# Optimization experiments

Measured on AMD Instinct MI355X. Metric: run time of the kernel, lower is better.

The kernel has to match this reference:

```python
"""One inference step of a hybrid flow-matching backbone: DEPTH layers with shared weights, two request groups.

Group (i), context pass: x_prompt (BATCH, SEQ, D_MODEL) are context tokens. They are modulated by the learned vector
c_ctx (D_MODEL,) and read only context tokens.
Group (ii), denoising step: x_sample (DEC_BATCH, DEC_SEQ, D_MODEL) are latent tokens on a grid with GRID_W columns
(row = t // GRID_W, col = t % GRID_W). They are modulated by c (DEC_BATCH, D_MODEL) and read their latent neighbours
plus the cached per-layer context tensors of PAST_LEN context tokens.

Each layer has two sub-layers, each with sandwich RMSNorm and adaLN modulation:
  1. A parallel-branch token mixer: A = 2-D neighbourhood attention, B = differential attention,
     C = bidirectional chunkwise retention, D = bidirectional RG-LRU. The branches are merged by per-channel
     sigmoid gates and followed by one output projection.
  2. A squared-ReLU MLP.

Cache / state inputs (P = PAST_LEN):
  cache_na_k, cache_na_v        : (DEC_BATCH, DEPTH, NA_HEADS, P, NA_DH)
  cache_diff_k                  : (DEC_BATCH, DEPTH, 2, DIFF_HEADS, P, DIFF_DH)   [k1|k2 components, no position]
  cache_diff_v                  : (DEC_BATCH, DEPTH, DIFF_HEADS, P, 2*DIFF_DH)
  state_ret_fwd, state_ret_bwd  : (DEC_BATCH, DEPTH, RET_HEADS, RET_DH, RET_DH)
  state_lru_fwd, state_lru_bwd  : (DEC_BATCH, DEPTH, LRU_WIDTH)

Returns the tuple
  (y_prompt (BATCH, SEQ, D_MODEL), y_sample (DEC_BATCH, DEC_SEQ, D_MODEL),
   new_na_k, new_na_v, new_diff_k, new_diff_v, new_ret_fwd, new_ret_bwd, new_lru_fwd, new_lru_bwd).
The new_* arrays use the layouts above, with BATCH leading and SEQ context tokens in place of P.
"""
import math
import jax, jax.numpy as jnp
from jax import lax
import numpy as np

D_MODEL = 1024
BATCH = 32
SEQ = 256
DEPTH = 4
DEC_BATCH = 4
DEC_SEQ = 2048
PAST_LEN = 512

GRID_W = 64
NA_HEADS = 8
NA_DH = 64
NA_ROWS = 8
NA_COLS = 16
NA_QCOL_BLOCK = 16
NA_KCOL_BLOCK = 32
DIFF_HEADS = 4
DIFF_DH = 64
RET_HEADS = 8
RET_DH = 64
RET_CHUNK = 128
LRU_WIDTH = 512
LRU_BLOCKS = 8
LRU_CONV = 4
LRU_C = 8.0
N_BRANCH = 4
BRANCH_W = 512
D_FF = 4 * D_MODEL
ROPE_BASE = 10000.0
QUERY_BLOCK = 128
EPS = 1e-6
NEG_INF = -1e30

NA_W = NA_HEADS * NA_DH
DIFF_QK_W = 2 * DIFF_HEADS * DIFF_DH
DIFF_V_W = DIFF_HEADS * 2 * DIFF_DH
RET_W = RET_HEADS * RET_DH
IN_WIDTHS = (NA_W, NA_W, NA_W, DIFF_QK_W, DIFF_QK_W, DIFF_V_W, RET_W, RET_W, RET_W, RET_W, LRU_WIDTH, LRU_WIDTH, N_BRANCH * D_MODEL)
IN_WIDTH = sum(IN_WIDTHS)


def rmsnorm(x, g):
    xf = x.astype(jnp.float32)
    y = xf * lax.rsqrt(jnp.mean(jnp.square(xf), axis=-1, keepdims=True) + EPS)
    return (y * g.astype(jnp.float32)).astype(x.dtype)


def modulation(cond, ada_w, ada_b):
    m = jax.nn.silu(cond) @ ada_w + ada_b
    return [part[:, None, :] for part in jnp.split(m, 6, axis=-1)]


def split_cols(z):
    outs = []
    start = 0
    for w in IN_WIDTHS:
        outs.append(z[..., start:start + w])
        start += w
    return outs


def split_heads(z, n_heads):
    b, t, _ = z.shape
    return z.reshape(b, t, n_heads, -1).transpose(0, 2, 1, 3)


def merge_heads(z):
    b, h, t, d = z.shape
    return z.transpose(0, 2, 1, 3).reshape(b, t, h * d)


def diff_qk_heads(z):
    b, t, _ = z.shape
    return z.reshape(b, t, 2, DIFF_HEADS, DIFF_DH).transpose(0, 2, 3, 1, 4)


def axial_angles(n, dim):
    t = jnp.arange(n)
    quarter = dim // 4
    inv = ROPE_BASE ** (-jnp.arange(quarter, dtype=jnp.float32) / quarter)
    ang_r = (t // GRID_W).astype(jnp.float32)[:, None] * inv
    ang_c = (t % GRID_W).astype(jnp.float32)[:, None] * inv
    return ang_r, ang_c


def rotate(x, ang):
    x1, x2 = jnp.split(x, 2, axis=-1)
    cos = jnp.cos(ang).astype(x.dtype)
    sin = jnp.sin(ang).astype(x.dtype)
    return jnp.concatenate([x1 * cos - x2 * sin, x2 * cos + x1 * sin], axis=-1)


def axial_rope(x, ang_r, ang_c):
    xr, xc = jnp.split(x, 2, axis=-1)
    return jnp.concatenate([rotate(xr, ang_r), rotate(xc, ang_c)], axis=-1)


def dense_attention(q, k, v):
    b, h, nq, d = q.shape
    nb = nq // QUERY_BLOCK
    scale = d ** -0.5
    qb = q.reshape(b, h, nb, QUERY_BLOCK, d).transpose(2, 0, 1, 3, 4)

    def one_block(qi):
        s = jnp.einsum('bhqd,bhkd->bhqk', qi, k).astype(jnp.float32) * scale
        p = jax.nn.softmax(s, axis=-1).astype(v.dtype)
        return jnp.einsum('bhqk,bhkd->bhqd', p, v)

    o = lax.map(one_block, qb)
    return o.transpose(1, 2, 0, 3, 4).reshape(b, h, nq, d)


def diff_attention(q, k, v, lam):
    b, _, h, nq, d = q.shape
    nb = nq // QUERY_BLOCK
    scale = d ** -0.5
    qb = q.reshape(b, 2, h, nb, QUERY_BLOCK, d).transpose(3, 0, 1, 2, 4, 5)

    def one_block(qi):
        s = jnp.einsum('bchqd,bchkd->bchqk', qi, k).astype(jnp.float32) * scale
        p = jax.nn.softmax(s, axis=-1)
        a = (p[:, 0] - lam * p[:, 1]).astype(v.dtype)
        return jnp.einsum('bhqk,bhkd->bhqd', a, v)

    o = lax.map(one_block, qb)
    return o.transpose(1, 2, 0, 3, 4).reshape(b, h, nq, v.shape[-1])


def neighbourhood_attention(q, k, v, k_ctx, v_ctx, rpb):
    b, h, n, d = q.shape
    rows = n // GRID_W
    kr = min(NA_ROWS, rows)
    ncb = GRID_W // NA_QCOL_BLOCK
    nloc = kr * NA_KCOL_BLOCK
    scale = d ** -0.5
    qcol = np.arange(GRID_W).reshape(ncb, NA_QCOL_BLOCK)
    kc0 = np.clip(np.arange(ncb) * NA_QCOL_BLOCK - NA_COLS // 2, 0, GRID_W - NA_KCOL_BLOCK)
    kcol = kc0[:, None] + np.arange(NA_KCOL_BLOCK)[None, :]
    cstart = np.clip(qcol - NA_COLS // 2, 0, GRID_W - NA_COLS)
    col_ok = jnp.asarray((kcol[:, None, :] >= cstart[:, :, None]) & (kcol[:, None, :] < cstart[:, :, None] + NA_COLS))
    dc_idx = np.clip(kcol[:, None, :] - qcol[:, :, None] + NA_COLS - 1, 0, 2 * NA_COLS - 2)
    bias_cols = rpb[:, :, dc_idx]
    kg = k.reshape(b, h, rows, GRID_W, d)
    vg = v.reshape(b, h, rows, GRID_W, d)
    qg = q.reshape(b, h, rows, ncb, NA_QCOL_BLOCK, d).transpose(2, 0, 1, 3, 4, 5)

    def one_row(args):
        r, qr = args
        rs = jnp.clip(r - kr // 2, 0, rows - kr)
        k_win = lax.dynamic_slice_in_dim(kg, rs, kr, axis=2)[:, :, :, kcol].transpose(0, 1, 3, 2, 4, 5)
        v_win = lax.dynamic_slice_in_dim(vg, rs, kr, axis=2)[:, :, :, kcol].transpose(0, 1, 3, 2, 4, 5)
        dr = rs + jnp.arange(kr) - r + NA_ROWS - 1
        bias = bias_cols[:, dr].transpose(0, 2, 3, 1, 4).astype(jnp.float32)
        s_loc = jnp.einsum('bhjqd,bhjikd->bhjqik', qr, k_win).astype(jnp.float32) * scale + bias
        s_loc = jnp.where(col_ok[:, :, None, :], s_loc, NEG_INF)
        s_ctx = jnp.einsum('bhjqd,bhpd->bhjqp', qr, k_ctx).astype(jnp.float32) * scale
        s = jnp.concatenate([s_loc.reshape(b, h, ncb, NA_QCOL_BLOCK, nloc), s_ctx], axis=-1)
        p = jax.nn.softmax(s, axis=-1).astype(v.dtype)
        o_loc = jnp.einsum('bhjqn,bhjnd->bhjqd', p[..., :nloc], v_win.reshape(b, h, ncb, nloc, d))
        o_ctx = jnp.einsum('bhjqp,bhpd->bhjqd', p[..., nloc:], v_ctx)
        return o_loc + o_ctx

    o = lax.map(one_row, (jnp.arange(rows), qg))
    return o.transpose(1, 2, 0, 3, 4, 5).reshape(b, h, n, d)


def retention_chunkwise(q, k, v, log_g, s0, include_diag):
    b, h, t, _ = q.shape
    dv = v.shape[-1]
    nc = t // RET_CHUNK
    f32 = jnp.float32
    pos = jnp.arange(RET_CHUNK, dtype=f32)
    rel = pos[:, None] - pos[None, :]
    mask = rel >= 0 if include_diag else rel > 0
    lg = log_g.astype(f32)
    dmat = jnp.where(mask, jnp.exp(jnp.where(mask, rel, 0.0) * lg[:, None, None]), 0.0)
    xi = jnp.exp((pos + 1.0) * lg[:, None])[..., None]
    zeta = jnp.exp((RET_CHUNK - 1.0 - pos) * lg[:, None])[..., None]
    g_chunk = jnp.exp(RET_CHUNK * lg)[:, None, None]

    def chunks(z):
        return z.astype(f32).reshape(b, h, nc, RET_CHUNK, -1).transpose(2, 0, 1, 3, 4)

    def step(s, qkv):
        qc, kc, vc = qkv
        inner = jnp.einsum('bhnd,bhmd->bhnm', qc, kc) * dmat
        o = jnp.einsum('bhnm,bhme->bhne', inner, vc) + jnp.einsum('bhnd,bhde->bhne', qc, s) * xi
        s = g_chunk * s + jnp.einsum('bhmd,bhme->bhde', kc * zeta, vc)
        return s, o

    s_fin, o = lax.scan(step, s0.astype(f32), (chunks(q), chunks(k), chunks(v)))
    return o.transpose(1, 2, 0, 3, 4).reshape(b, h, t, dv), s_fin


def retention_bidir(q, k, v, lg_f, lg_b, s_f0, s_b0):
    o_f, s_f = retention_chunkwise(q, k, v, lg_f, s_f0, True)
    o_b, s_b = retention_chunkwise(q[:, :, ::-1], k[:, :, ::-1], v[:, :, ::-1], lg_b, s_b0, False)
    return o_f + o_b[:, :, ::-1], s_f, s_b


def centred_dwconv(x, w, bias):
    ch = x.shape[-1]
    y = lax.conv_general_dilated(x, w[:, None, :].astype(x.dtype), window_strides=(1,),
                                 padding=[((LRU_CONV - 1) // 2, LRU_CONV // 2)],
                                 dimension_numbers=('NWC', 'WIO', 'NWC'), feature_group_count=ch)
    return y + bias


def rglru_gates(x, wa, ba, wx, bx, lam):
    b, t, w = x.shape
    xf = x.astype(jnp.float32)
    xb = xf.reshape(b, t, LRU_BLOCKS, -1)
    r = jax.nn.sigmoid(jnp.einsum('btnd,nde->btne', xb, wa.astype(jnp.float32)).reshape(b, t, w) + ba.astype(jnp.float32))
    i = jax.nn.sigmoid(jnp.einsum('btnd,nde->btne', xb, wx.astype(jnp.float32)).reshape(b, t, w) + bx.astype(jnp.float32))
    log_a = -LRU_C * r * jax.nn.softplus(-lam.astype(jnp.float32))
    a = jnp.exp(log_a)
    u = jnp.sqrt(-jnp.expm1(2.0 * log_a)) * (i * xf)
    return a, u


def linear_scan(a, u, h0):
    u = u.at[:, 0].add(a[:, 0] * h0.astype(jnp.float32))

    def combine(left, right):
        a_l, u_l = left
        a_r, u_r = right
        return a_l * a_r, a_r * u_l + u_r

    _, hs = lax.associative_scan(combine, (a, u), axis=1)
    return hs


def rglru_bidir(x, p_fwd, p_bwd, h_f0, h_b0):
    a, u = rglru_gates(x, *p_fwd)
    h_f = linear_scan(a, u, h_f0)
    a, u = rglru_gates(x[:, ::-1], *p_bwd)
    h_b = linear_scan(a, u, h_b0)
    return h_f + h_b[:, ::-1], h_f[:, -1], h_b[:, -1]


def merge_branches(ys, gate_logits, w_branch, w_out):
    y = jnp.stack(ys, axis=-2)
    proj = jnp.einsum('btkw,kwd->btkd', y, w_branch)
    g = jax.nn.sigmoid(gate_logits.reshape(gate_logits.shape[:-1] + (N_BRANCH, D_MODEL)))
    return jnp.sum(g * proj, axis=-2) @ w_out


def mixer(h, P, l, ctx):
    b, t, _ = h.shape
    (na_q, na_k, na_v, df_q, df_k, df_v, rt_q, rt_k, rt_v, rt_g, lr_x, lr_g, gate_logits) = split_cols(h @ P['w_in'])
    qa, ka, va = split_heads(na_q, NA_HEADS), split_heads(na_k, NA_HEADS), split_heads(na_v, NA_HEADS)
    qb, kb, vb = diff_qk_heads(df_q), diff_qk_heads(df_k), split_heads(df_v, DIFF_HEADS)
    lam_init = 0.8 - 0.6 * math.exp(-0.3 * l)
    lam = (jnp.exp(jnp.sum(P['diff_lq1'].astype(jnp.float32) * P['diff_lk1'].astype(jnp.float32)))
           - jnp.exp(jnp.sum(P['diff_lq2'].astype(jnp.float32) * P['diff_lk2'].astype(jnp.float32))) + lam_init)
    qc = split_heads(rt_q, RET_HEADS)
    kc = split_heads(rt_k, RET_HEADS) * (RET_DH ** -0.5)
    vc = split_heads(rt_v, RET_HEADS)
    lg_f = jnp.log1p(-jnp.exp(P['ret_theta_fwd'].astype(jnp.float32)))
    lg_b = jnp.log1p(-jnp.exp(P['ret_theta_bwd'].astype(jnp.float32)))
    xd = centred_dwconv(lr_x, P['lru_conv_w'], P['lru_conv_b'])
    if ctx is None:
        ya_h = dense_attention(qa, ka, va)
        yb_h = diff_attention(qb, kb, vb, lam)
        s_rf0 = jnp.zeros((b, RET_HEADS, RET_DH, RET_DH), jnp.float32)
        s_rb0 = jnp.zeros((b, RET_HEADS, RET_DH, RET_DH), jnp.float32)
        h_lf0 = jnp.zeros((b, LRU_WIDTH), jnp.float32)
        h_lb0 = jnp.zeros((b, LRU_WIDTH), jnp.float32)
    else:
        (c_na_k, c_na_v, c_df_k, c_df_v, s_rf0, s_rb0, h_lf0, h_lb0) = ctx
        ya_h = neighbourhood_attention(qa, ka, va, c_na_k, c_na_v, P['na_rpb'])
        ang_r, ang_c = axial_angles(t, DIFF_DH)
        qb_rot = axial_rope(qb, ang_r, ang_c)
        kb_rot = axial_rope(kb, ang_r, ang_c)
        yb_h = diff_attention(qb_rot, jnp.concatenate([kb_rot, c_df_k], axis=3),
                              jnp.concatenate([vb, c_df_v], axis=2), lam)
    oc, s_rf, s_rb = retention_bidir(qc, kc, vc, lg_f, lg_b, s_rf0, s_rb0)
    hd, h_lf, h_lb = rglru_bidir(xd, P['lru_fwd'], P['lru_bwd'], h_lf0, h_lb0)
    ya = merge_heads(ya_h)
    yb = merge_heads(rmsnorm(yb_h, P['diff_norm']) * (1.0 - lam_init))
    yc = merge_heads(rmsnorm(oc, P['ret_norm'].reshape(RET_HEADS, 1, RET_DH)).astype(h.dtype)) * jax.nn.silu(rt_g)
    yd = hd.astype(h.dtype) * jax.nn.gelu(lr_g)
    out = merge_branches((ya, yb, yc, yd), gate_logits, P['w_branch'], P['w_out'])
    return out, (ka, va, kb, vb, s_rf, s_rb, h_lf, h_lb)


def trunk_layer(x, cond, P, l, ctx):
    sh1, sc1, g1, sh2, sc2, g2 = modulation(cond, P['ada_w'], P['ada_b'])
    h = rmsnorm(x, P['norm_mix_pre']) * (1.0 + sc1) + sh1
    y, ctx_out = mixer(h, P, l, ctx)
    x = x + g1 * rmsnorm(y, P['norm_mix_post'])
    h = rmsnorm(x, P['norm_ffn_pre']) * (1.0 + sc2) + sh2
    y = jnp.square(jax.nn.relu(h @ P['mlp_w1'])) @ P['mlp_w2']
    x = x + g2 * rmsnorm(y, P['norm_ffn_post'])
    return x, ctx_out


def setup_inputs(seed: int = 0) -> dict:
    key = jax.random.key(seed)
    keys = iter(jax.random.split(key, 64))
    D = D_MODEL

    def nrm(shape, scale=1.0):
        return jax.random.normal(next(keys), shape, jnp.float32) * scale

    def gain(shape):
        return 1.0 + nrm(shape, 0.05)

    def lru_lambda():
        u = jax.random.uniform(next(keys), (DEPTH, LRU_WIDTH), jnp.float32, 0.9, 0.999)
        s = u ** (1.0 / LRU_C)
        return jnp.log(s) - jnp.log1p(-s)

    theta0 = jnp.linspace(math.log(1.0 / 32.0), math.log(1.0 / 512.0), RET_HEADS, dtype=jnp.float32)
    bw = LRU_WIDTH // LRU_BLOCKS
    return {
        'x_prompt': nrm((BATCH, SEQ, D)),
        'x_sample': nrm((DEC_BATCH, DEC_SEQ, D)),
        'cache_na_k': nrm((DEC_BATCH, DEPTH, NA_HEADS, PAST_LEN, NA_DH)),
        'cache_na_v': nrm((DEC_BATCH, DEPTH, NA_HEADS, PAST_LEN, NA_DH)),
        'cache_diff_k': nrm((DEC_BATCH, DEPTH, 2, DIFF_HEADS, PAST_LEN, DIFF_DH)),
        'cache_diff_v': nrm((DEC_BATCH, DEPTH, DIFF_HEADS, PAST_LEN, 2 * DIFF_DH)),
        'state_ret_fwd': nrm((DEC_BATCH, DEPTH, RET_HEADS, RET_DH, RET_DH), 0.5),
        'state_ret_bwd': nrm((DEC_BATCH, DEPTH, RET_HEADS, RET_DH, RET_DH), 0.5),
        'state_lru_fwd': nrm((DEC_BATCH, DEPTH, LRU_WIDTH), 0.5),
        'state_lru_bwd': nrm((DEC_BATCH, DEPTH, LRU_WIDTH), 0.5),
        'c': nrm((DEC_BATCH, D)),
        'c_ctx': nrm((D,)),
        'ada_w': nrm((DEPTH, D, 6 * D), 0.5 * D ** -0.5),
        'ada_b': nrm((DEPTH, 6 * D), 0.02),
        'norm_mix_pre': gain((DEPTH, D)),
        'norm_mix_post': gain((DEPTH, D)),
        'norm_ffn_pre': gain((DEPTH, D)),
        'norm_ffn_post': gain((DEPTH, D)),
        'w_in': nrm((DEPTH, D, IN_WIDTH), D ** -0.5),
        'na_rpb': nrm((DEPTH, NA_HEADS, 2 * NA_ROWS - 1, 2 * NA_COLS - 1), 0.5),
        'diff_lq1': nrm((DEPTH, DIFF_DH), 0.1),
        'diff_lk1': nrm((DEPTH, DIFF_DH), 0.1),
        'diff_lq2': nrm((DEPTH, DIFF_DH), 0.1),
        'diff_lk2': nrm((DEPTH, DIFF_DH), 0.1),
        'diff_norm': gain((DEPTH, 2 * DIFF_DH)),
        'ret_theta_fwd': theta0 + nrm((DEPTH, RET_HEADS), 0.05),
        'ret_theta_bwd': theta0 + nrm((DEPTH, RET_HEADS), 0.05),
        'ret_norm': gain((DEPTH, RET_W)),
        'lru_conv_w': nrm((DEPTH, LRU_CONV, LRU_WIDTH), LRU_CONV ** -0.5),
        'lru_conv_b': nrm((DEPTH, LRU_WIDTH), 0.02),
        'lru_wa_fwd': nrm((DEPTH, LRU_BLOCKS, bw, bw), bw ** -0.5),
        'lru_ba_fwd': nrm((DEPTH, LRU_WIDTH), 0.02),
        'lru_wx_fwd': nrm((DEPTH, LRU_BLOCKS, bw, bw), bw ** -0.5),
        'lru_bx_fwd': nrm((DEPTH, LRU_WIDTH), 0.02),
        'lru_lam_fwd': lru_lambda(),
        'lru_wa_bwd': nrm((DEPTH, LRU_BLOCKS, bw, bw), bw ** -0.5),
        'lru_ba_bwd': nrm((DEPTH, LRU_WIDTH), 0.02),
        'lru_wx_bwd': nrm((DEPTH, LRU_BLOCKS, bw, bw), bw ** -0.5),
        'lru_bx_bwd': nrm((DEPTH, LRU_WIDTH), 0.02),
        'lru_lam_bwd': lru_lambda(),
        'w_branch': nrm((DEPTH, N_BRANCH, BRANCH_W, D), BRANCH_W ** -0.5),
        'w_out': nrm((DEPTH, D, D), D ** -0.5),
        'mlp_w1': nrm((DEPTH, D, D_FF), D ** -0.5),
        'mlp_w2': nrm((DEPTH, D_FF, D), D_FF ** -0.5),
    }


def reference(x_prompt, x_sample, cache_na_k, cache_na_v, cache_diff_k, cache_diff_v,
              state_ret_fwd, state_ret_bwd, state_lru_fwd, state_lru_bwd, c, c_ctx,
              ada_w, ada_b, norm_mix_pre, norm_mix_post, norm_ffn_pre, norm_ffn_post, w_in, na_rpb,
              diff_lq1, diff_lk1, diff_lq2, diff_lk2, diff_norm, ret_theta_fwd, ret_theta_bwd, ret_norm,
              lru_conv_w, lru_conv_b, lru_wa_fwd, lru_ba_fwd, lru_wx_fwd, lru_bx_fwd, lru_lam_fwd,
              lru_wa_bwd, lru_ba_bwd, lru_wx_bwd, lru_bx_bwd, lru_lam_bwd,
              w_branch, w_out, mlp_w1, mlp_w2):
    y_p = x_prompt
    y_s = x_sample
    ctx_outs = []
    for l in range(DEPTH):
        P = {
            'ada_w': ada_w[l], 'ada_b': ada_b[l],
            'norm_mix_pre': norm_mix_pre[l], 'norm_mix_post': norm_mix_post[l],
            'norm_ffn_pre': norm_ffn_pre[l], 'norm_ffn_post': norm_ffn_post[l],
            'w_in': w_in[l], 'na_rpb': na_rpb[l],
            'diff_lq1': diff_lq1[l], 'diff_lk1': diff_lk1[l], 'diff_lq2': diff_lq2[l], 'diff_lk2': diff_lk2[l],
            'diff_norm': diff_norm[l],
            'ret_theta_fwd': ret_theta_fwd[l], 'ret_theta_bwd': ret_theta_bwd[l], 'ret_norm': ret_norm[l],
            'lru_conv_w': lru_conv_w[l], 'lru_conv_b': lru_conv_b[l],
            'lru_fwd': (lru_wa_fwd[l], lru_ba_fwd[l], lru_wx_fwd[l], lru_bx_fwd[l], lru_lam_fwd[l]),
            'lru_bwd': (lru_wa_bwd[l], lru_ba_bwd[l], lru_wx_bwd[l], lru_bx_bwd[l], lru_lam_bwd[l]),
            'w_branch': w_branch[l], 'w_out': w_out[l],
            'mlp_w1': mlp_w1[l], 'mlp_w2': mlp_w2[l],
        }
        y_p, ctx_l = trunk_layer(y_p, c_ctx[None, :], P, l, None)
        ctx_outs.append(ctx_l)
        cached = (cache_na_k[:, l], cache_na_v[:, l], cache_diff_k[:, l], cache_diff_v[:, l],
                  state_ret_fwd[:, l], state_ret_bwd[:, l], state_lru_fwd[:, l], state_lru_bwd[:, l])
        y_s, _ = trunk_layer(y_s, c, P, l, cached)
    new_na_k = jnp.stack([o[0] for o in ctx_outs], axis=1)
    new_na_v = jnp.stack([o[1] for o in ctx_outs], axis=1)
    new_diff_k = jnp.stack([o[2] for o in ctx_outs], axis=1)
    new_diff_v = jnp.stack([o[3] for o in ctx_outs], axis=1)
    new_ret_fwd = jnp.stack([o[4] for o in ctx_outs], axis=1)
    new_ret_bwd = jnp.stack([o[5] for o in ctx_outs], axis=1)
    new_lru_fwd = jnp.stack([o[6] for o in ctx_outs], axis=1)
    new_lru_bwd = jnp.stack([o[7] for o in ctx_outs], axis=1)
    return (y_p, y_s, new_na_k, new_na_v, new_diff_k, new_diff_v, new_ret_fwd, new_ret_bwd, new_lru_fwd, new_lru_bwd)
```

## Files before the change

kernel.hip:

```cpp
#include <hip/hip_runtime.h>
#include <hip/hip_cooperative_groups.h>
#include <cstdio>
namespace cg = cooperative_groups;

#ifndef ONE_LAUNCH
#define ONE_LAUNCH 1
#endif

typedef unsigned short bf16_t;
using bf16x8 = __attribute__((ext_vector_type(8))) short;
using bf16x4 = __attribute__((ext_vector_type(4))) short;
using f32x4 = __attribute__((ext_vector_type(4))) float;
using u32x4 = __attribute__((ext_vector_type(4))) unsigned;
#define DI __device__ __forceinline__
#define MFMA16(a, b, c) __builtin_amdgcn_mfma_f32_16x16x32_bf16((a), (b), (c), 0, 0, 0)

struct P {
  const float* in[44];
  float* out;
  char* ws;
};

constexpr int D = 1024, NCTX = 8192;
constexpr int ZLD = 4160;
constexpr int ZC_NAQ = 0, ZC_NAK = 512, ZC_DFQ = 1024, ZC_DFK = 1536, ZC_RTQ = 2048, ZC_RTK = 2560, ZC_RTG = 3072,
              ZC_LRX = 3584;
constexpr int LDT = 72;

constexpr size_t WS_WIN = 0;
constexpr size_t WS_WBR = WS_WIN + (size_t)10240 * 1024 * 2;
constexpr size_t WS_WOUT = WS_WBR + (size_t)1024 * 2048 * 2;
constexpr size_t WS_W1 = WS_WOUT + (size_t)1024 * 1024 * 2;
constexpr size_t WS_W2 = WS_W1 + (size_t)4096 * 1024 * 2;
constexpr size_t WS_WLRU = WS_W2 + (size_t)4096 * 1024 * 2;
constexpr size_t WS_CKNA = WS_WLRU + (size_t)32 * 4096 * 2;
constexpr size_t WS_CVNA = WS_CKNA + (size_t)4 * 262144 * 2;
constexpr size_t WS_CKDF = WS_CVNA + (size_t)4 * 262144 * 2;
constexpr size_t WS_CVDF = WS_CKDF + (size_t)4 * 262144 * 2;
constexpr size_t WS_MOD = WS_CVDF + (size_t)4 * 262144 * 2;
constexpr size_t WS_H = WS_MOD + (size_t)4 * 5 * 6144 * 4;
constexpr size_t WS_Y4 = WS_H + (size_t)16384 * 1024 * 2;
constexpr size_t WS_VTNA = WS_Y4 + (size_t)16384 * 2048 * 2;
constexpr size_t WS_VTDF = WS_VTNA + (size_t)16384 * 512 * 2;
constexpr size_t WS_VTRT = WS_VTDF + (size_t)16384 * 512 * 2;
constexpr size_t WS_KTRT = WS_VTRT + (size_t)16384 * 512 * 2;
constexpr size_t WS_Z = WS_KTRT + (size_t)8192 * 512 * 2;
constexpr size_t WS_GF = WS_Z + (size_t)16384 * ZLD * 2;
constexpr size_t WS_Y = WS_Z;
constexpr size_t WS_U = WS_Z + (size_t)16384 * 1024 * 4;
constexpr size_t WS_LA = WS_GF + (size_t)16384 * 4096 * 2;
constexpr size_t WS_LU = WS_LA + (size_t)2 * 16384 * 512 * 2;
constexpr size_t WS_HF = WS_LU + (size_t)2 * 16384 * 512 * 2;
constexpr size_t WS_LG = WS_HF + (size_t)16384 * 512 * 2;
constexpr size_t WS_BAR = WS_LG + (size_t)16384 * 512 * 2;
constexpr size_t WS_END = WS_BAR + 16384;

constexpr size_t O_NAK = 16777216, O_NAV = 33554432, O_DFK = 50331648, O_DFV = 67108864, O_RF = 83886080,
                 O_RB = 88080384, O_LF = 92274688, O_LB = 92340224;
constexpr int VT_LAT = 4194304;

constexpr int SMEM_BYTES = 59392;

DI int otid() {
  int t = threadIdx.x;
  asm volatile("" : "+v"(t));
  return t;
}
typedef __bf16 hwbf2 __attribute__((ext_vector_type(2)));
typedef float f32v2 __attribute__((ext_vector_type(2)));
using u32x2 = __attribute__((ext_vector_type(2))) unsigned;
DI unsigned pk2(float a, float b) {
  f32v2 v = {a, b};
  return __builtin_bit_cast(unsigned, __builtin_convertvector(v, hwbf2));
}
DI bf16_t f2bf(float x) { return (bf16_t)(pk2(x, 0.f) & 0xffffu); }
DI float bf2f(bf16_t b) { return __uint_as_float(((unsigned)b) << 16); }
DI float bfs2f(short b) { return __uint_as_float(((unsigned)(unsigned short)b) << 16); }
DI float wave_sum(float v) {
#pragma unroll
  for (int o = 32; o > 0; o >>= 1) v += __shfl_xor(v, o);
  return v;
}
DI float sigmoidf_(float x) { return 1.f / (1.f + __expf(-x)); }
DI float gelu_tanh(float x) {
  float u = 0.7978845608028654f * (x + 0.044715f * x * x * x);
  return 0.5f * x * (1.f + tanhf(u));
}
DI bf16x8 pack8(const f32x4& a, const f32x4& b) {
  u32x4 r = {pk2(a[0], a[1]), pk2(a[2], a[3]), pk2(b[0], b[1]), pk2(b[2], b[3])};
  return __builtin_bit_cast(bf16x8, r);
}
DI bf16x4 pack4(float a, float b, float c, float d) {
  u32x2 r = {pk2(a, b), pk2(c, d)};
  return __builtin_bit_cast(bf16x4, r);
}

template <int NI>
DI void gemm_mainloop(const bf16_t* __restrict__ A, int lda, const bf16_t* __restrict__ Bt, int ldb, int K, int row0,
                      int col0, bf16_t* sA, bf16_t* sB, f32x4 (&acc)[4][NI]) {
  const int tid = otid(), lane = tid & 63, wid = tid >> 6;
  const int wm = wid >> 1, wn = wid & 1, fr = lane & 15, fq = lane >> 4;
  const bf16_t* Ag = A + (size_t)row0 * lda;
  const bf16_t* Bg = Bt + (size_t)col0 * ldb;
  u32x4 ra[4], rb[NI];
#pragma unroll
  for (int i = 0; i < 4; ++i) {
    int id = tid + i * 256, r = id >> 3, c = (id & 7) * 8;
    ra[i] = *(const u32x4*)(Ag + (size_t)r * lda + c);
  }
#pragma unroll
  for (int i = 0; i < NI; ++i) {
    int id = tid + i * 256, r = id >> 3, c = (id & 7) * 8;
    rb[i] = *(const u32x4*)(Bg + (size_t)r * ldb + c);
  }
#pragma unroll
  for (int i = 0; i < 4; ++i) {
    int id = tid + i * 256, r = id >> 3, c = (id & 7) * 8;
    *(u32x4*)(sA + r * LDT + c) = ra[i];
  }
#pragma unroll
  for (int i = 0; i < NI; ++i) {
    int id = tid + i * 256, r = id >> 3, c = (id & 7) * 8;
    *(u32x4*)(sB + r * LDT + c) = rb[i];
  }
  __syncthreads();
  for (int k0 = 0; k0 < K; k0 += 64) {
    const bool more = (k0 + 64) < K;
    if (more) {
#pragma unroll
      for (int i = 0; i < 4; ++i) {
        int id = tid + i * 256, r = id >> 3, c = (id & 7) * 8;
        ra[i] = *(const u32x4*)(Ag + (size_t)r * lda + k0 + 64 + c);
      }
#pragma unroll
      for (int i = 0; i < NI; ++i) {
        int id = tid + i * 256, r = id >> 3, c = (id & 7) * 8;
        rb[i] = *(const u32x4*)(Bg + (size_t)r * ldb + k0 + 64 + c);
      }
    }
#pragma unroll
    for (int ks = 0; ks < 2; ++ks) {
      bf16x8 af[4], bfr[NI];
#pragma unroll
      for (int mi = 0; mi < 4; ++mi) af[mi] = *(const bf16x8*)(sA + (wm * 64 + mi * 16 + fr) * LDT + ks * 32 + fq * 8);
#pragma unroll
      for (int ni = 0; ni < NI; ++ni) bfr[ni] = *(const bf16x8*)(sB + (wn * NI * 16 + ni * 16 + fr) * LDT + ks * 32 + fq * 8);
#pragma unroll
      for (int mi = 0; mi < 4; ++mi)
#pragma unroll
        for (int ni = 0; ni < NI; ++ni) acc[mi][ni] = MFMA16(af[mi], bfr[ni], acc[mi][ni]);
    }
    __syncthreads();
    if (more) {
#pragma unroll
      for (int i = 0; i < 4; ++i) {
        int id = tid + i * 256, r = id >> 3, c = (id & 7) * 8;
        *(u32x4*)(sA + r * LDT + c) = ra[i];
      }
#pragma unroll
      for (int i = 0; i < NI; ++i) {
        int id = tid + i * 256, r = id >> 3, c = (id & 7) * 8;
        *(u32x4*)(sB + r * LDT + c) = rb[i];
      }
      __syncthreads();
    }
  }
}

DI void zero_acc(f32x4 (&acc)[4][4]) {
#pragma unroll
  for (int mi = 0; mi < 4; ++mi)
#pragma unroll
    for (int ni = 0; ni < 4; ++ni) acc[mi][ni] = f32x4{0.f, 0.f, 0.f, 0.f};
}
DI void tile_of(int id, int ntn, int& tm, int& tn) {
  int band = id / (16 * ntn), rem = id % (16 * ntn);
  tm = band * 16 + (rem & 15);
  tn = rem >> 4;
}

DI void epi_in(const P& p, int l, int row0, int col0, f32x4 (&acc)[4][4]) {
  const int tid_ = otid(), lane = tid_ & 63, wid = tid_ >> 6, wm = wid >> 1, wn = wid & 1, fr = lane & 15, fq = lane >> 4;
  const int seg = col0 >> 9;
  const bool ctx = row0 < NCTX;
  bf16_t* Z = (bf16_t*)(p.ws + WS_Z);
  const int rbase = row0 + wm * 64;
  const int cseg0 = (col0 & 511) + wn * 64;

  if (!ctx && (seg == 3 || seg == 4)) {
    const float inv = powf(10000.f, -(float)fr * (1.f / 16.f));
#pragma unroll
    for (int mi = 0; mi < 4; ++mi)
#pragma unroll
      for (int i = 0; i < 4; ++i) {
        int r = rbase + mi * 16 + fq * 4 + i;
        int t = (r - NCTX) & 2047;
        float gr = (float)(t >> 6), gc = (float)(t & 63);
        float sr, cr, sc, cc;
        sincosf(gr * inv, &sr, &cr);
        sincosf(gc * inv, &sc, &cc);
        float a0 = acc[mi][0][i], a1 = acc[mi][1][i], a2 = acc[mi][2][i], a3 = acc[mi][3][i];
        acc[mi][0][i] = a0 * cr - a1 * sr;
        acc[mi][1][i] = a1 * cr + a0 * sr;
        acc[mi][2][i] = a2 * cc - a3 * sc;
        acc[mi][3][i] = a3 * cc + a2 * sc;
      }
  }

  int zc = -1, tf = 0;
  bf16_t* VT = nullptr;
  switch (seg) {
    case 0: zc = ZC_NAQ; break;
    case 1: zc = ZC_NAK; break;
    case 2: VT = (bf16_t*)(p.ws + WS_VTNA); break;
    case 3: zc = ZC_DFQ; break;
    case 4: zc = ZC_DFK; break;
    case 5: VT = (bf16_t*)(p.ws + WS_VTDF); break;
    case 6: zc = ZC_RTQ; break;
    case 7: zc = ZC_RTK; tf = 4; break;
    case 8: VT = (bf16_t*)(p.ws + WS_VTRT); break;
    case 9: zc = ZC_RTG; tf = 1; break;
    case 10: zc = ZC_LRX; break;
    case 11: break;
    default: break;
  }
  if (seg >= 12) {
    bf16_t* GF = (bf16_t*)(p.ws + WS_GF);
    const int k = (seg - 12) >> 1, tn = ((col0 - 6144) & 1023) >> 7, tm = row0 >> 7;
    bf16_t* dst = GF + ((((size_t)k * 128 + tm) * 8 + tn) * 256 + tid_) * 64;
#pragma unroll
    for (int mi = 0; mi < 4; ++mi)
#pragma unroll
      for (int ni = 0; ni < 4; ++ni)
        *(bf16x4*)(dst + (mi * 4 + ni) * 4) = pack4(sigmoidf_(acc[mi][ni][0]), sigmoidf_(acc[mi][ni][1]), sigmoidf_(acc[mi][ni][2]), sigmoidf_(acc[mi][ni][3]));
    return;
  }

  if (zc >= 0) {
#pragma unroll
    for (int mi = 0; mi < 4; ++mi)
#pragma unroll
      for (int ni = 0; ni < 4; ++ni)
#pragma unroll
        for (int i = 0; i < 4; ++i) {
          int r = rbase + mi * 16 + fq * 4 + i;
          int c = cseg0 + ni * 16 + fr;
          float v = acc[mi][ni][i];
          if (tf == 1) v = v * sigmoidf_(v);
          else if (tf == 2) v = gelu_tanh(v);
          else if (tf == 3) v = sigmoidf_(v);
          else if (tf == 4) v = v * 0.125f;
          Z[(size_t)r * ZLD + zc + c] = f2bf(v);
        }
  }
  if (VT != nullptr || (seg == 7 && ctx)) {
    bf16_t* T_ = (seg == 7) ? (bf16_t*)(p.ws + WS_KTRT) : VT;
    const float scl = (seg == 7) ? 0.125f : 1.f;
#pragma unroll
    for (int mi = 0; mi < 4; ++mi)
#pragma unroll
      for (int ni = 0; ni < 4; ++ni) {
        int r0 = rbase + mi * 16 + fq * 4;
        int c = cseg0 + ni * 16 + fr;
        size_t idx;
        if (r0 < NCTX) {
          int b = r0 >> 8, t = r0 & 255;
          idx = ((size_t)(b * 512 + c)) * 256 + t;
        } else {
          int rr = r0 - NCTX, b = rr >> 11, t = rr & 2047;
          idx = (size_t)VT_LAT + ((size_t)(b * 512 + c)) * 2048 + t;
        }
        *(bf16x4*)(T_ + idx) = pack4(acc[mi][ni][0] * scl, acc[mi][ni][1] * scl, acc[mi][ni][2] * scl, acc[mi][ni][3] * scl);
      }
  }
  if (seg == 11) {
    bf16_t* LG = (bf16_t*)(p.ws + WS_LG);
#pragma unroll
    for (int mi = 0; mi < 4; ++mi)
#pragma unroll
      for (int ni = 0; ni < 4; ++ni) {
        int r0 = rbase + mi * 16 + fq * 4;
        int c = cseg0 + ni * 16 + fr;
        size_t idx = ((size_t)(r0 >> 6) * 512 + c) * 64 + (r0 & 63);
        *(bf16x4*)(LG + idx) = pack4(gelu_tanh(acc[mi][ni][0]), gelu_tanh(acc[mi][ni][1]), gelu_tanh(acc[mi][ni][2]), gelu_tanh(acc[mi][ni][3]));
      }
  }
  if (ctx && (seg == 1 || seg == 2 || seg == 4 || seg == 5)) {
    float* out = p.out;
#pragma unroll
    for (int mi = 0; mi < 4; ++mi)
#pragma unroll
      for (int ni = 0; ni < 4; ++ni)
#pragma unroll
        for (int i = 0; i < 4; ++i) {
          int r = rbase + mi * 16 + fq * 4 + i;
          int c = cseg0 + ni * 16 + fr;
          int b = r >> 8, t = r & 255;
          size_t off;
          if (seg == 1 || seg == 2) {
            int h = c >> 6, d = c & 63;
            off = (seg == 1 ? O_NAK : O_NAV) + ((((size_t)(b * 4 + l) * 8 + h) * 256 + t) * 64 + d);
          } else if (seg == 4) {
            int comp = c >> 8, h = (c >> 6) & 3, d = c & 63;
            off = O_DFK + (((((size_t)(b * 4 + l) * 2 + comp) * 4 + h) * 256 + t) * 64 + d);
          } else {
            int h = c >> 7, d = c & 127;
            off = O_DFV + ((((size_t)(b * 4 + l) * 4 + h) * 256 + t) * 128 + d);
          }
          out[off] = acc[mi][ni][i];
        }
  }
}

DI void phase_gin(const P& p, int l, char* smem) {
  bf16_t* sA = (bf16_t*)smem;
  bf16_t* sB = sA + 128 * LDT;
  const bf16_t* A = (const bf16_t*)(p.ws + WS_H);
  const bf16_t* Bt = (const bf16_t*)(p.ws + WS_WIN);
  const int ntn = 80, total = 128 * ntn;
  for (int id = blockIdx.x; id < total; id += gridDim.x) {
    int tm, tn;
    tile_of(id, ntn, tm, tn);
    f32x4 acc[4][4];
    zero_acc(acc);
    gemm_mainloop<4>(A, 1024, Bt, 1024, 1024, tm * 128, tn * 128, sA, sB, acc);
    epi_in(p, l, tm * 128, tn * 128, acc);
  }
}

DI void phase_merge(const P& p, char* smem) {
  bf16_t* sA = (bf16_t*)smem;
  bf16_t* sB = sA + 128 * LDT;
  const bf16_t* Y4 = (const bf16_t*)(p.ws + WS_Y4);
  const bf16_t* WB = (const bf16_t*)(p.ws + WS_WBR);
  const bf16_t* GF = (const bf16_t*)(p.ws + WS_GF);
  bf16_t* G = (bf16_t*)(p.ws + WS_H);
  const int tid_ = otid(), lane = tid_ & 63, wid = tid_ >> 6, wm = wid >> 1, wn = wid & 1, fr = lane & 15, fq = lane >> 4;
  const int ntn = 16, total = 128 * ntn;
  for (int id = blockIdx.x; id < total; id += gridDim.x) {
    int tm, t64;
    tile_of(id, ntn, tm, t64);
    const int row0 = tm * 128, col0 = t64 * 64;
    f32x4 o[4][2];
#pragma unroll
    for (int mi = 0; mi < 4; ++mi) { o[mi][0] = f32x4{0.f, 0.f, 0.f, 0.f}; o[mi][1] = f32x4{0.f, 0.f, 0.f, 0.f}; }
#pragma unroll 1
    for (int k = 0; k < 4; ++k) {
      const bf16_t* gsrc = GF + ((((size_t)k * 128 + tm) * 8 + (t64 >> 1)) * 256 + (wm * 2 + (t64 & 1)) * 64 + lane) * 64 + wn * 8;
      bf16x8 gq[4];
#pragma unroll
      for (int mi = 0; mi < 4; ++mi) gq[mi] = *(const bf16x8*)(gsrc + mi * 16);
      f32x4 acc[4][2];
#pragma unroll
      for (int mi = 0; mi < 4; ++mi) { acc[mi][0] = f32x4{0.f, 0.f, 0.f, 0.f}; acc[mi][1] = f32x4{0.f, 0.f, 0.f, 0.f}; }
      gemm_mainloop<2>(Y4 + k * 512, 2048, WB + k * 512, 2048, 512, row0, col0, sA, sB, acc);
#pragma unroll
      for (int mi = 0; mi < 4; ++mi)
#pragma unroll
        for (int nj = 0; nj < 2; ++nj)
#pragma unroll
          for (int i = 0; i < 4; ++i) o[mi][nj][i] += bfs2f(gq[mi][nj * 4 + i]) * acc[mi][nj][i];
    }
#pragma unroll
    for (int mi = 0; mi < 4; ++mi)
#pragma unroll
      for (int nj = 0; nj < 2; ++nj)
#pragma unroll
        for (int i = 0; i < 4; ++i) {
          int r = row0 + wm * 64 + mi * 16 + fq * 4 + i;
          int c = col0 + wn * 32 + nj * 16 + fr;
          G[(size_t)r * 1024 + c] = f2bf(o[mi][nj][i]);
        }
  }
}

template <int MODE>
DI void phase_gemm_plain(const bf16_t* A, int K, const bf16_t* Bt, int N, void* outp, char* smem) {
  bf16_t* sA = (bf16_t*)smem;
  bf16_t* sB = sA + 128 * LDT;
  const int tid_ = otid(), lane = tid_ & 63, wid = tid_ >> 6, wm = wid >> 1, wn = wid & 1, fr = lane & 15, fq = lane >> 4;
  const int ntn = N / 128, total = 128 * ntn;
  for (int id = blockIdx.x; id < total; id += gridDim.x) {
    int tm, tn;
    tile_of(id, ntn, tm, tn);
    const int row0 = tm * 128, col0 = tn * 128;
    f32x4 acc[4][4];
    zero_acc(acc);
    gemm_mainloop<4>(A, K, Bt, K, K, row0, col0, sA, sB, acc);
#pragma unroll
    for (int mi = 0; mi < 4; ++mi)
#pragma unroll
      for (int ni = 0; ni < 4; ++ni)
#pragma unroll
        for (int i = 0; i < 4; ++i) {
          int r = row0 + wm * 64 + mi * 16 + fq * 4 + i;
          int c = col0 + wn * 64 + ni * 16 + fr;
          float v = acc[mi][ni][i];
          if (MODE == 0) {
            ((float*)outp)[(size_t)r * N + c] = v;
          } else {
            v = fmaxf(v, 0.f);
            ((bf16_t*)outp)[(size_t)r * N + c] = f2bf(v * v);
          }
        }
  }
}

DI void phase_mod(const P& p, char* smem) {
  float* ssil = (float*)smem;
  float* red = ssil + 5 * 1024;
  const int tid = otid();
  float* MOD = (float*)(p.ws + WS_MOD);
  for (int idx = tid; idx < 5120; idx += 256) {
    int j = idx >> 10, k = idx & 1023;
    float cv = (j == 0) ? p.in[11][k] : p.in[10][(j - 1) * 1024 + k];
    ssil[idx] = cv / (1.f + expf(-cv));
  }
  __syncthreads();
  const int cl = tid & 63, kg = tid >> 6;
  for (int item = blockIdx.x; item < 384; item += gridDim.x) {
    int l = item / 96, cgp = item % 96;
    int col = cgp * 64 + cl;
    const float* W = p.in[12] + (size_t)l * 1024 * 6144 + col;
    float a0 = 0, a1 = 0, a2 = 0, a3 = 0, a4 = 0;
    for (int k = kg * 256; k < kg * 256 + 256; ++k) {
      float w = W[(size_t)k * 6144];
      a0 += ssil[k] * w;
      a1 += ssil[1024 + k] * w;
      a2 += ssil[2048 + k] * w;
      a3 += ssil[3072 + k] * w;
      a4 += ssil[4096 + k] * w;
    }
    red[(kg * 5 + 0) * 64 + cl] = a0;
    red[(kg * 5 + 1) * 64 + cl] = a1;
    red[(kg * 5 + 2) * 64 + cl] = a2;
    red[(kg * 5 + 3) * 64 + cl] = a3;
    red[(kg * 5 + 4) * 64 + cl] = a4;
    __syncthreads();
    if (kg == 0) {
      float bias = p.in[13][l * 6144 + col];
#pragma unroll
      for (int j = 0; j < 5; ++j) {
        float s = red[(0 * 5 + j) * 64 + cl] + red[(1 * 5 + j) * 64 + cl] + red[(2 * 5 + j) * 64 + cl] + red[(3 * 5 + j) * 64 + cl];
        MOD[(size_t)(l * 5 + j) * 6144 + col] = s + bias;
      }
    }
    __syncthreads();
  }
}

DI void transpose_tile(const float* __restrict__ src, int lds_, bf16_t* __restrict__ dst, int ldd, float* tile) {
  const int tid = otid();
#pragma unroll 4
  for (int i = 0; i < 16; ++i) {
    int idx = tid + i * 256, r = idx >> 6, c = idx & 63;
    tile[r * 65 + c] = src[(size_t)r * lds_ + c];
  }
  __syncthreads();
#pragma unroll 4
  for (int i = 0; i < 16; ++i) {
    int idx = tid + i * 256, c = idx >> 6, r = idx & 63;
    dst[(size_t)c * ldd + r] = f2bf(tile[r * 65 + c]);
  }
  __syncthreads();
}

DI void phase_convert(const P& p, int l, char* smem) {
  float* tile = (float*)smem;
  char* ws = p.ws;
  const int NJ = 6432;
  for (int j = blockIdx.x; j < NJ; j += gridDim.x) {
    int q = j;
    if (q < 2560) {
      int tr = q / 160, tc = q % 160;
      transpose_tile(p.in[18] + (size_t)l * 1024 * 10240 + (size_t)tr * 64 * 10240 + tc * 64, 10240,
                     (bf16_t*)(ws + WS_WIN) + (size_t)tc * 64 * 1024 + tr * 64, 1024, tile);
      continue;
    }
    q -= 2560;
    if (q < 512) {
      int tr = q / 16, tc = q % 16;
      transpose_tile(p.in[40] + (size_t)l * 2048 * 1024 + (size_t)tr * 64 * 1024 + tc * 64, 1024,
                     (bf16_t*)(ws + WS_WBR) + (size_t)tc * 64 * 2048 + tr * 64, 2048, tile);
      continue;
    }
    q -= 512;
    if (q < 256) {
      int tr = q / 16, tc = q % 16;
      transpose_tile(p.in[41] + (size_t)l * 1024 * 1024 + (size_t)tr * 64 * 1024 + tc * 64, 1024,
                     (bf16_t*)(ws + WS_WOUT) + (size_t)tc * 64 * 1024 + tr * 64, 1024, tile);
      continue;
    }
    q -= 256;
    if (q < 1024) {
      int tr = q / 64, tc = q % 64;
      transpose_tile(p.in[42] + (size_t)l * 1024 * 4096 + (size_t)tr * 64 * 4096 + tc * 64, 4096,
                     (bf16_t*)(ws + WS_W1) + (size_t)tc * 64 * 1024 + tr * 64, 1024, tile);
      continue;
    }
    q -= 1024;
    if (q < 1024) {
      int tr = q / 16, tc = q % 16;
      transpose_tile(p.in[43] + (size_t)l * 4096 * 1024 + (size_t)tr * 64 * 1024 + tc * 64, 1024,
                     (bf16_t*)(ws + WS_W2) + (size_t)tc * 64 * 4096 + tr * 64, 4096, tile);
      continue;
    }
    q -= 1024;
    if (q < 32) {
      int type = q >> 3, n = q & 7;
      const float* src = (type == 0 ? p.in[30] : type == 1 ? p.in[32] : type == 2 ? p.in[35] : p.in[37]) + (size_t)(l * 8 + n) * 4096;
      transpose_tile(src, 64, (bf16_t*)(ws + WS_WLRU) + (size_t)(type * 8 + n) * 4096, 64, tile);
      continue;
    }
    q -= 32;
    if (q < 256) {
      int bh = q >> 3, tr = q & 7, b = bh >> 3, h = bh & 7;
      transpose_tile(p.in[3] + ((size_t)((b * 4 + l) * 8 + h)) * 32768 + (size_t)tr * 64 * 64, 64,
                     (bf16_t*)(ws + WS_CVNA) + (size_t)bh * 32768 + tr * 64, 512, tile);
      continue;
    }
    q -= 256;
    if (q < 256) {
      int bh = q >> 4, t2 = q & 15, tr = t2 >> 1, tc = t2 & 1, b = bh >> 2, h = bh & 3;
      transpose_tile(p.in[5] + ((size_t)((b * 4 + l) * 4 + h)) * 65536 + (size_t)tr * 64 * 128 + tc * 64, 128,
                     (bf16_t*)(ws + WS_CVDF) + (size_t)bh * 65536 + (size_t)tc * 64 * 512 + tr * 64, 512, tile);
      continue;
    }
    q -= 256;
    {
      int tensor = q >> 8, b = (q >> 6) & 3, chunk = q & 63;
      const float* src = (tensor == 0 ? p.in[2] : p.in[4]) + (size_t)(b * 4 + l) * 262144 + (size_t)chunk * 4096;
      bf16_t* dst = (bf16_t*)(ws + (tensor == 0 ? WS_CKNA : WS_CKDF)) + (size_t)b * 262144 + (size_t)chunk * 4096;
#pragma unroll
      for (int i = 0; i < 4; ++i) {
        int e = (otid() + i * 256) * 4;
        float4 v = *(const float4*)(src + e);
        *(bf16x4*)(dst + e) = pack4(v.x, v.y, v.z, v.w);
      }
    }
  }
}

DI void phase_row(const P& p, int l, int mode) {
  const int tid_ = otid(), lane = tid_ & 63, wid = tid_ >> 6;
  const float* MOD = (const float*)(p.ws + WS_MOD);
  float* X = p.out;
  bf16_t* H = (bf16_t*)(p.ws + WS_H);
  const float* Y = (const float*)(p.ws + WS_Y);
  const bool from_inputs = (mode == 0 || (mode == 1 && l == 0));
  auto xsrc = [&](int r) -> const float* {
    return from_inputs ? ((r < NCTX) ? (p.in[0] + (size_t)r * D) : (p.in[1] + (size_t)(r - NCTX) * D)) : (X + (size_t)r * D);
  };
  int rb = blockIdx.x;
  if (rb >= 4096) return;
  float4 xn[4], yn[4];
  {
    const int r = rb * 4 + wid;
    const float* xs = xsrc(r);
#pragma unroll
    for (int j = 0; j < 4; ++j) xn[j] = *(const float4*)(xs + j * 256 + lane * 4);
    if (mode != 0) {
#pragma unroll
      for (int j = 0; j < 4; ++j) yn[j] = *(const float4*)(Y + (size_t)r * D + j * 256 + lane * 4);
    }
  }
  for (; rb < 4096; rb += gridDim.x) {
    const int r = rb * 4 + wid;
    const int mi = r < NCTX ? 0 : 1 + ((r - NCTX) >> 11);
    float4 xv[4], yv[4];
#pragma unroll
    for (int j = 0; j < 4; ++j) { xv[j] = xn[j]; yv[j] = yn[j]; }
    {
      const int rbn = (rb + (int)gridDim.x < 4096) ? rb + (int)gridDim.x : rb;
      const int rn = rbn * 4 + wid;
      const float* xs = xsrc(rn);
#pragma unroll
      for (int j = 0; j < 4; ++j) xn[j] = *(const float4*)(xs + j * 256 + lane * 4);
      if (mode != 0) {
#pragma unroll
        for (int j = 0; j < 4; ++j) yn[j] = *(const float4*)(Y + (size_t)rn * D + j * 256 + lane * 4);
      }
    }
    if (mode != 0) {
      float ss = 0.f;
#pragma unroll
      for (int j = 0; j < 4; ++j) ss += yv[j].x * yv[j].x + yv[j].y * yv[j].y + yv[j].z * yv[j].z + yv[j].w * yv[j].w;
      ss = wave_sum(ss);
      const float rs = rsqrtf(ss * (1.f / 1024.f) + 1e-6f);
      const float* gpost = (mode == 1 ? p.in[15] : p.in[17]) + l * D;
      const float* gate = MOD + (size_t)(l * 5 + mi) * 6144 + (mode == 1 ? 2048 : 5120);
#pragma unroll
      for (int j = 0; j < 4; ++j) {
        float4 g = *(const float4*)(gpost + j * 256 + lane * 4);
        float4 gt = *(const float4*)(gate + j * 256 + lane * 4);
        xv[j].x += gt.x * (yv[j].x * rs * g.x);
        xv[j].y += gt.y * (yv[j].y * rs * g.y);
        xv[j].z += gt.z * (yv[j].z * rs * g.z);
        xv[j].w += gt.w * (yv[j].w * rs * g.w);
        *(float4*)(X + (size_t)r * D + j * 256 + lane * 4) = xv[j];
      }
    }
    int ln, off_sh, off_sc;
    const float* gpre;
    if (mode == 0) { ln = 0; gpre = p.in[14]; off_sh = 0; off_sc = 1024; }
    else if (mode == 1) { ln = l; gpre = p.in[16] + l * D; off_sh = 3072; off_sc = 4096; }
    else { ln = l + 1; gpre = p.in[14] + (l + 1) * D; off_sh = 0; off_sc = 1024; }
    if (ln < 4) {
      float ss = 0.f;
#pragma unroll
      for (int j = 0; j < 4; ++j) ss += xv[j].x * xv[j].x + xv[j].y * xv[j].y + xv[j].z * xv[j].z + xv[j].w * xv[j].w;
      ss = wave_sum(ss);
      const float rs = rsqrtf(ss * (1.f / 1024.f) + 1e-6f);
      const float* mrow = MOD + (size_t)(ln * 5 + mi) * 6144;
#pragma unroll
      for (int j = 0; j < 4; ++j) {
        int c = j * 256 + lane * 4;
        float4 g = *(const float4*)(gpre + c);
        float4 sc = *(const float4*)(mrow + off_sc + c);
        float4 sh = *(const float4*)(mrow + off_sh + c);
        *(bf16x4*)(H + (size_t)r * D + c) = pack4(xv[j].x * rs * g.x * (1.f + sc.x) + sh.x, xv[j].y * rs * g.y * (1.f + sc.y) + sh.y,
                                                  xv[j].z * rs * g.z * (1.f + sc.z) + sh.z, xv[j].w * rs * g.w * (1.f + sc.w) + sh.w);
      }
    }
  }
}

constexpr int ATT_BUF = 192 * LDT;
DI void qk_scores(const bf16x8 (&qf)[2], const bf16_t* sK, f32x4 (&S)[4], int fr, int fq) {
#pragma unroll
  for (int s = 0; s < 4; ++s) {
    f32x4 z = {0.f, 0.f, 0.f, 0.f};
#pragma unroll
    for (int ks = 0; ks < 2; ++ks) {
      bf16x8 a = *(const bf16x8*)(sK + (16 * s + fr) * LDT + ks * 32 + fq * 8);
      z = MFMA16(a, qf[ks], z);
    }
    S[s] = z;
  }
}
template <int DV>
DI void pv_step(const bf16x8 (&pb)[2], const bf16_t* sV, f32x4 (&O)[DV / 16], int fr, int fq) {
#pragma unroll
  for (int dt = 0; dt < DV / 16; ++dt) {
#pragma unroll
    for (int s2 = 0; s2 < 2; ++s2) {
      const bf16_t* base = sV + (dt * 16 + fr) * LDT + 32 * s2 + 4 * fq;
      bf16x4 lo = *(const bf16x4*)base;
      bf16x4 hi = *(const bf16x4*)(base + 16);
      bf16x8 a = __builtin_shufflevector(lo, hi, 0, 1, 2, 3, 4, 5, 6, 7);
      O[dt] = MFMA16(a, pb[s2], O[dt]);
    }
  }
}
template <int DV>
DI void softmax_pv(f32x4 (&S)[4], const bf16_t* sV, f32x4 (&O)[DV / 16], float& m, float& lsum, int fr, int fq) {
  float tm = -1e30f;
#pragma unroll
  for (int s = 0; s < 4; ++s)
#pragma unroll
    for (int i = 0; i < 4; ++i) tm = fmaxf(tm, S[s][i]);
  tm = fmaxf(tm, __shfl_xor(tm, 16));
  tm = fmaxf(tm, __shfl_xor(tm, 32));
  const float mn = fmaxf(m, tm);
  const float alpha = __expf(m - mn);
  m = mn;
  float ps = 0.f;
#pragma unroll
  for (int s = 0; s < 4; ++s)
#pragma unroll
    for (int i = 0; i < 4; ++i) {
      float pv = __expf(S[s][i] - mn);
      S[s][i] = pv;
      ps += pv;
    }
  lsum = lsum * alpha + ps;
#pragma unroll
  for (int dt = 0; dt < DV / 16; ++dt) {
    O[dt][0] *= alpha; O[dt][1] *= alpha; O[dt][2] *= alpha; O[dt][3] *= alpha;
  }
  bf16x8 pb[2];
  pb[0] = pack8(S[0], S[1]);
  pb[1] = pack8(S[2], S[3]);
  pv_step<DV>(pb, sV, O, fr, fq);
}
template <int DV, bool SOFTMAX, class TileFn, class ScoreFn>
DI void attn_loop(int ntiles, TileFn&& tile, ScoreFn&& score, const bf16x8 (&qf)[2], f32x4 (&O)[DV / 16], float& m, float& lsum,
                  bf16_t* smem, int tid) {
  const int lane = tid & 63, fr = lane & 15, fq = lane >> 4;
  u32x4 rk[2], rv[DV / 32];
  auto gload = [&](int j) {
    const bf16_t* Kg; const bf16_t* Vg; int ldk, ldv;
    tile(j, Kg, ldk, Vg, ldv);
#pragma unroll
    for (int i = 0; i < 2; ++i) {
      int id = tid + i * 256, r = id >> 3, c = (id & 7) * 8;
      rk[i] = *(const u32x4*)(Kg + (size_t)r * ldk + c);
    }
#pragma unroll
    for (int i = 0; i < DV / 32; ++i) {
      int id = tid + i * 256, r = id >> 3, c = (id & 7) * 8;
      rv[i] = *(const u32x4*)(Vg + (size_t)r * ldv + c);
    }
  };
  auto sstore = [&](int buf) {
    bf16_t* sK = smem + buf * ATT_BUF;
    bf16_t* sV = sK + 64 * LDT;
#pragma unroll
    for (int i = 0; i < 2; ++i) {
      int id = tid + i * 256, r = id >> 3, c = (id & 7) * 8;
      *(u32x4*)(sK + r * LDT + c) = rk[i];
    }
#pragma unroll
    for (int i = 0; i < DV / 32; ++i) {
      int id = tid + i * 256, r = id >> 3, c = (id & 7) * 8;
      *(u32x4*)(sV + r * LDT + c) = rv[i];
    }
  };
  gload(0);
  sstore(0);
  __syncthreads();
  for (int j = 0; j < ntiles; ++j) {
    const int jn = (j + 1 < ntiles) ? j + 1 : j;
    gload(jn);
    const bf16_t* sK = smem + (j & 1) * ATT_BUF;
    const bf16_t* sV = sK + 64 * LDT;
    f32x4 S[4];
    qk_scores(qf, sK, S, fr, fq);
    score(j, S);
    if (SOFTMAX) {
      softmax_pv<DV>(S, sV, O, m, lsum, fr, fq);
    } else {
      bf16x8 pb[2];
      pb[0] = pack8(S[0], S[1]);
      pb[1] = pack8(S[2], S[3]);
      pv_step<DV>(pb, sV, O, fr, fq);
    }
    sstore((j + 1) & 1);
    __syncthreads();
  }
}
DI void scale_scores(f32x4 (&S)[4]) {
#pragma unroll
  for (int s = 0; s < 4; ++s) { S[s][0] *= 0.125f; S[s][1] *= 0.125f; S[s][2] *= 0.125f; S[s][3] *= 0.125f; }
}

DI void dense_item(const P& p, int b, int h, int qb, char* smem) {
  const int tid = otid(), lane = tid & 63, wid = tid >> 6, fr = lane & 15, fq = lane >> 4;
  const bf16_t* Z = (const bf16_t*)(p.ws + WS_Z);
  const bf16_t* VT = (const bf16_t*)(p.ws + WS_VTNA) + (size_t)(b * 512 + h * 64) * 256;
  bf16_t* Y4 = (bf16_t*)(p.ws + WS_Y4);
  const int rowbase = b * 256;
  const int qrow = rowbase + qb * 64 + wid * 16 + fr;
  bf16x8 qf[2];
#pragma unroll
  for (int ks = 0; ks < 2; ++ks) qf[ks] = *(const bf16x8*)(Z + (size_t)qrow * ZLD + ZC_NAQ + h * 64 + ks * 32 + fq * 8);
  f32x4 O[4];
#pragma unroll
  for (int dt = 0; dt < 4; ++dt) O[dt] = f32x4{0.f, 0.f, 0.f, 0.f};
  float m = -1e30f, lsum = 0.f;
  const bf16_t* Kb = Z + (size_t)rowbase * ZLD + ZC_NAK + h * 64;
  attn_loop<64, true>(4,
      [&](int j, const bf16_t*& Kg, int& ldk, const bf16_t*& Vg, int& ldv) { Kg = Kb + (size_t)j * 64 * ZLD; ldk = ZLD; Vg = VT + j * 64; ldv = 256; },
      [&](int, f32x4 (&S)[4]) { scale_scores(S); }, qf, O, m, lsum, (bf16_t*)smem, tid);
  float lt = lsum + __shfl_xor(lsum, 16);
  lt += __shfl_xor(lt, 32);
  const float inv = 1.f / lt;
#pragma unroll
  for (int dt = 0; dt < 4; ++dt)
    *(bf16x4*)(Y4 + (size_t)qrow * 2048 + h * 64 + dt * 16 + fq * 4) = pack4(O[dt][0] * inv, O[dt][1] * inv, O[dt][2] * inv, O[dt][3] * inv);
}

DI void na_item(const P& p, int l, int b, int h, int r, char* smem) {
  float* srpb = (float*)((bf16_t*)smem + 2 * ATT_BUF);
  const int tid = otid(), lane = tid & 63, wid = tid >> 6, fr = lane & 15, fq = lane >> 4;
  const bf16_t* Z = (const bf16_t*)(p.ws + WS_Z);
  const bf16_t* VT = (const bf16_t*)(p.ws + WS_VTNA) + VT_LAT + (size_t)(b * 512 + h * 64) * 2048;
  const bf16_t* CK = (const bf16_t*)(p.ws + WS_CKNA) + (size_t)(b * 8 + h) * 32768;
  const bf16_t* CVT = (const bf16_t*)(p.ws + WS_CVNA) + (size_t)(b * 8 + h) * 32768;
  bf16_t* Y4 = (bf16_t*)(p.ws + WS_Y4);
  for (int i = tid; i < 465; i += 256) srpb[i] = p.in[19][(size_t)(l * 8 + h) * 465 + i];
  const int rowbase = NCTX + b * 2048;
  const int qcol = wid * 16 + fr;
  const int qrow = rowbase + r * 64 + qcol;
  bf16x8 qf[2];
#pragma unroll
  for (int ks = 0; ks < 2; ++ks) qf[ks] = *(const bf16x8*)(Z + (size_t)qrow * ZLD + ZC_NAQ + h * 64 + ks * 32 + fq * 8);
  f32x4 O[4];
#pragma unroll
  for (int dt = 0; dt < 4; ++dt) O[dt] = f32x4{0.f, 0.f, 0.f, 0.f};
  float m = -1e30f, lsum = 0.f;
  int rs = r - 4;
  rs = rs < 0 ? 0 : (rs > 24 ? 24 : rs);
  int cstart = qcol - 8;
  cstart = cstart < 0 ? 0 : (cstart > 48 ? 48 : cstart);
  const bf16_t* Kb = Z + (size_t)rowbase * ZLD + ZC_NAK + h * 64;
  attn_loop<64, true>(16,
      [&](int j, const bf16_t*& Kg, int& ldk, const bf16_t*& Vg, int& ldv) {
        if (j < 8) { Kg = Kb + (size_t)(rs + j) * 64 * ZLD; ldk = ZLD; Vg = VT + (rs + j) * 64; ldv = 2048; }
        else { Kg = CK + (size_t)(j - 8) * 64 * 64; ldk = 64; Vg = CVT + (j - 8) * 64; ldv = 512; }
      },
      [&](int j, f32x4 (&S)[4]) {
        if (j < 8) {
          const int dr = rs + j - r + 7;
#pragma unroll
          for (int s = 0; s < 4; ++s)
#pragma unroll
            for (int i = 0; i < 4; ++i) {
              int kcol = s * 16 + fq * 4 + i;
              bool ok = (kcol >= cstart) && (kcol < cstart + 16);
              int dc = kcol - qcol + 15;
              dc = dc < 0 ? 0 : (dc > 30 ? 30 : dc);
              float bias = srpb[dr * 31 + dc];
              S[s][i] = ok ? (S[s][i] * 0.125f + bias) : -1e30f;
            }
        } else {
          scale_scores(S);
        }
      },
      qf, O, m, lsum, (bf16_t*)smem, tid);
  float lt = lsum + __shfl_xor(lsum, 16);
  lt += __shfl_xor(lt, 32);
  const float inv = 1.f / lt;
#pragma unroll
  for (int dt = 0; dt < 4; ++dt)
    *(bf16x4*)(Y4 + (size_t)qrow * 2048 + h * 64 + dt * 16 + fq * 4) = pack4(O[dt][0] * inv, O[dt][1] * inv, O[dt][2] * inv, O[dt][3] * inv);
}

DI void diff_item(const P& p, int l, bool latent, int b, int h, int qb, char* smem) {
  const int tid = otid(), lane = tid & 63, wid = tid >> 6, fr = lane & 15, fq = lane >> 4;
  const bf16_t* Z = (const bf16_t*)(p.ws + WS_Z);
  const int T = latent ? 2048 : 256;
  const int rowbase = latent ? NCTX + b * 2048 : b * 256;
  const bf16_t* VT = (const bf16_t*)(p.ws + WS_VTDF) + (latent ? (size_t)VT_LAT + (size_t)(b * 512 + h * 128) * 2048 : (size_t)(b * 512 + h * 128) * 256);
  const bf16_t* CVT = (const bf16_t*)(p.ws + WS_CVDF) + (size_t)(b * 4 + h) * 65536;
  bf16_t* Y4 = (bf16_t*)(p.ws + WS_Y4);
  const int qrow = rowbase + qb * 64 + wid * 16 + fr;
  float d1 = p.in[20][l * 64 + lane] * p.in[21][l * 64 + lane];
  float d2 = p.in[22][l * 64 + lane] * p.in[23][l * 64 + lane];
  d1 = wave_sum(d1);
  d2 = wave_sum(d2);
  const float lam_init = 0.8f - 0.6f * expf(-0.3f * (float)l);
  const float lam = expf(d1) - expf(d2) + lam_init;
  const int nown = T >> 6;
  const int ntiles = nown + (latent ? 8 : 0);

  f32x4 O1[8];
  f32x4 O[8];
#pragma unroll 1
  for (int comp = 0; comp < 2; ++comp) {
    bf16x8 qf[2];
#pragma unroll
    for (int ks = 0; ks < 2; ++ks) qf[ks] = *(const bf16x8*)(Z + (size_t)qrow * ZLD + ZC_DFQ + comp * 256 + h * 64 + ks * 32 + fq * 8);
#pragma unroll
    for (int dt = 0; dt < 8; ++dt) O[dt] = f32x4{0.f, 0.f, 0.f, 0.f};
    float m = -1e30f, lsum = 0.f;
    const bf16_t* Kb = Z + (size_t)rowbase * ZLD + ZC_DFK + comp * 256 + h * 64;
    const bf16_t* CK = (const bf16_t*)(p.ws + WS_CKDF) + (size_t)((b * 2 + comp) * 4 + h) * 32768;
    attn_loop<128, true>(ntiles,
        [&](int j, const bf16_t*& Kg, int& ldk, const bf16_t*& Vg, int& ldv) {
          if (j < nown) { Kg = Kb + (size_t)j * 64 * ZLD; ldk = ZLD; Vg = VT + j * 64; ldv = T; }
          else { Kg = CK + (size_t)(j - nown) * 64 * 64; ldk = 64; Vg = CVT + (j - nown) * 64; ldv = 512; }
        },
        [&](int, f32x4 (&S)[4]) { scale_scores(S); }, qf, O, m, lsum, (bf16_t*)smem, tid);
    float lt = lsum + __shfl_xor(lsum, 16);
    lt += __shfl_xor(lt, 32);
    const float inv = 1.f / lt;
    if (comp == 0) {
#pragma unroll
      for (int dt = 0; dt < 8; ++dt) { O1[dt][0] = O[dt][0] * inv; O1[dt][1] = O[dt][1] * inv; O1[dt][2] = O[dt][2] * inv; O1[dt][3] = O[dt][3] * inv; }
    } else {
#pragma unroll
      for (int dt = 0; dt < 8; ++dt) {
        O[dt][0] = O1[dt][0] - lam * (O[dt][0] * inv);
        O[dt][1] = O1[dt][1] - lam * (O[dt][1] * inv);
        O[dt][2] = O1[dt][2] - lam * (O[dt][2] * inv);
        O[dt][3] = O1[dt][3] - lam * (O[dt][3] * inv);
      }
    }
  }
  float ss = 0.f;
#pragma unroll
  for (int dt = 0; dt < 8; ++dt) ss += O[dt][0] * O[dt][0] + O[dt][1] * O[dt][1] + O[dt][2] * O[dt][2] + O[dt][3] * O[dt][3];
  ss += __shfl_xor(ss, 16);
  ss += __shfl_xor(ss, 32);
  const float rsn = rsqrtf(ss * (1.f / 128.f) + 1e-6f) * (1.f - lam_init);
  const float* gn = p.in[24] + l * 128;
#pragma unroll
  for (int dt = 0; dt < 8; ++dt) {
    int dv = dt * 16 + fq * 4;
    float4 g = *(const float4*)(gn + dv);
    *(bf16x4*)(Y4 + (size_t)qrow * 2048 + 512 + h * 128 + dv) = pack4(O[dt][0] * rsn * g.x, O[dt][1] * rsn * g.y, O[dt][2] * rsn * g.z, O[dt][3] * rsn * g.w);
  }
}

DI void ret_item(const P& p, int l, bool latent, int b, int h, int qb, char* smem) {
  bf16_t* sV0 = (bf16_t*)smem + 64 * LDT;
  const int tid = otid(), lane = tid & 63, wid = tid >> 6, fr = lane & 15, fq = lane >> 4;
  const bf16_t* Z = (const bf16_t*)(p.ws + WS_Z);
  const int T = latent ? 2048 : 256;
  const int rowbase = latent ? NCTX + b * 2048 : b * 256;
  const bf16_t* VT = (const bf16_t*)(p.ws + WS_VTRT) + (latent ? (size_t)VT_LAT + (size_t)(b * 512 + h * 64) * 2048 : (size_t)(b * 512 + h * 64) * 256);
  bf16_t* Y4 = (bf16_t*)(p.ws + WS_Y4);
  const int tq = qb * 64 + wid * 16 + fr;
  const int qrow = rowbase + tq;
  const float lgf = log1pf(-expf(p.in[25][l * 8 + h]));
  const float lgb = log1pf(-expf(p.in[26][l * 8 + h]));
  bf16x8 qf[2];
#pragma unroll
  for (int ks = 0; ks < 2; ++ks) qf[ks] = *(const bf16x8*)(Z + (size_t)qrow * ZLD + ZC_RTQ + h * 64 + ks * 32 + fq * 8);
  f32x4 O[4];
#pragma unroll
  for (int dt = 0; dt < 4; ++dt) O[dt] = f32x4{0.f, 0.f, 0.f, 0.f};
  float mdummy = 0.f, ldummy = 0.f;
  const bf16_t* Kb = Z + (size_t)rowbase * ZLD + ZC_RTK + h * 64;
  attn_loop<64, false>(T >> 6,
      [&](int j, const bf16_t*& Kg, int& ldk, const bf16_t*& Vg, int& ldv) { Kg = Kb + (size_t)j * 64 * ZLD; ldk = ZLD; Vg = VT + j * 64; ldv = T; },
      [&](int j, f32x4 (&S)[4]) {
#pragma unroll
        for (int s = 0; s < 4; ++s)
#pragma unroll
          for (int i = 0; i < 4; ++i) {
            int tk = j * 64 + s * 16 + fq * 4 + i;
            int dd = tq - tk;
            float w = dd >= 0 ? __expf(lgf * (float)dd) : __expf(lgb * (float)(-dd));
            S[s][i] *= w;
          }
      },
      qf, O, mdummy, ldummy, (bf16_t*)smem, tid);
  if (latent) {
    for (int dir = 0; dir < 2; ++dir) {
      const float* S0 = (dir == 0 ? p.in[6] : p.in[7]) + ((size_t)((b * 4 + l) * 8 + h)) * 4096;
#pragma unroll
      for (int i = 0; i < 4; ++i) {
        int e = (tid + i * 256) * 4;
        float4 v = *(const float4*)(S0 + e);
        int dk = e >> 6, dv = e & 63;
        sV0[(dv + 0) * LDT + dk] = f2bf(v.x);
        sV0[(dv + 1) * LDT + dk] = f2bf(v.y);
        sV0[(dv + 2) * LDT + dk] = f2bf(v.z);
        sV0[(dv + 3) * LDT + dk] = f2bf(v.w);
      }
      __syncthreads();
      const float sc = dir == 0 ? __expf(lgf * (float)(tq + 1)) : __expf(lgb * (float)(T - tq));
      bf16x8 pb[2];
#pragma unroll
      for (int s2 = 0; s2 < 2; ++s2) {
        const bf16_t* qp = Z + (size_t)qrow * ZLD + ZC_RTQ + h * 64 + 32 * s2 + 4 * fq;
        bf16x4 lo = *(const bf16x4*)qp;
        bf16x4 hi = *(const bf16x4*)(qp + 16);
        f32x4 flo = {bfs2f(lo[0]) * sc, bfs2f(lo[1]) * sc, bfs2f(lo[2]) * sc, bfs2f(lo[3]) * sc};
        f32x4 fhi = {bfs2f(hi[0]) * sc, bfs2f(hi[1]) * sc, bfs2f(hi[2]) * sc, bfs2f(hi[3]) * sc};
        pb[s2] = pack8(flo, fhi);
      }
      pv_step<64>(pb, sV0, O, fr, fq);
      __syncthreads();
    }
  }
  float ss = 0.f;
#pragma unroll
  for (int dt = 0; dt < 4; ++dt) ss += O[dt][0] * O[dt][0] + O[dt][1] * O[dt][1] + O[dt][2] * O[dt][2] + O[dt][3] * O[dt][3];
  ss += __shfl_xor(ss, 16);
  ss += __shfl_xor(ss, 32);
  const float rsn = rsqrtf(ss * (1.f / 64.f) + 1e-6f);
  const float* gn = p.in[27] + l * 512 + h * 64;
#pragma unroll
  for (int dt = 0; dt < 4; ++dt) {
    int dv = dt * 16 + fq * 4;
    float4 g = *(const float4*)(gn + dv);
    bf16x4 sg = *(const bf16x4*)(Z + (size_t)qrow * ZLD + ZC_RTG + h * 64 + dv);
    *(bf16x4*)(Y4 + (size_t)qrow * 2048 + 1024 + h * 64 + dv) =
        pack4(O[dt][0] * rsn * g.x * bfs2f(sg[0]), O[dt][1] * rsn * g.y * bfs2f(sg[1]), O[dt][2] * rsn * g.z * bfs2f(sg[2]), O[dt][3] * rsn * g.w * bfs2f(sg[3]));
  }
}

DI void ret_state_item(const P& p, int l, int b, int h) {
  const int tid_ = otid(), lane = tid_ & 63, wid = tid_ >> 6, fr = lane & 15, fq = lane >> 4;
  const bf16_t* KT = (const bf16_t*)(p.ws + WS_KTRT) + (size_t)(b * 512 + h * 64) * 256;
  const bf16_t* VT = (const bf16_t*)(p.ws + WS_VTRT) + (size_t)(b * 512 + h * 64) * 256;
  const float lgf = log1pf(-expf(p.in[25][l * 8 + h]));
  const float lgb = log1pf(-expf(p.in[26][l * 8 + h]));
  f32x4 af[4], ab[4];
#pragma unroll
  for (int nt = 0; nt < 4; ++nt) { af[nt] = f32x4{0.f, 0.f, 0.f, 0.f}; ab[nt] = f32x4{0.f, 0.f, 0.f, 0.f}; }
  for (int ks = 0; ks < 8; ++ks) {
    const int t0 = ks * 32 + fq * 8;
    bf16x8 kraw = *(const bf16x8*)(KT + (size_t)(wid * 16 + fr) * 256 + t0);
    bf16x8 kf, kb;
#pragma unroll
    for (int j = 0; j < 8; ++j) {
      float kv = bfs2f(kraw[j]);
      int t = t0 + j;
      kf[j] = (short)f2bf(kv * __expf(lgf * (float)(255 - t)));
      kb[j] = (short)f2bf(kv * __expf(lgb * (float)t));
    }
#pragma unroll
    for (int nt = 0; nt < 4; ++nt) {
      bf16x8 vb = *(const bf16x8*)(VT + (size_t)(nt * 16 + fr) * 256 + t0);
      af[nt] = MFMA16(kf, vb, af[nt]);
      ab[nt] = MFMA16(kb, vb, ab[nt]);
    }
  }
  float* of = p.out + O_RF + ((size_t)((b * 4 + l) * 8 + h)) * 4096;
  float* ob = p.out + O_RB + ((size_t)((b * 4 + l) * 8 + h)) * 4096;
#pragma unroll
  for (int nt = 0; nt < 4; ++nt)
#pragma unroll
    for (int i = 0; i < 4; ++i) {
      int dk = wid * 16 + fq * 4 + i, dv = nt * 16 + fr;
      of[dk * 64 + dv] = af[nt][i];
      ob[dk * 64 + dv] = ab[nt][i];
    }
}

DI void lru_gates_item(const P& p, int l, int chunk, int n, char* smem) {
  float* XDf = (float*)smem;
  bf16_t* XDb = (bf16_t*)(XDf + 4096);
  const int tid = otid(), lane = tid & 63, wid = tid >> 6, fr = lane & 15, fq = lane >> 4;
  const int row0 = chunk * 64;
  const bool latent = row0 >= NCTX;
  const int T = latent ? 2048 : 256;
  const int tseq0 = latent ? ((row0 - NCTX) & 2047) : (row0 & 255);
  const bf16_t* Z = (const bf16_t*)(p.ws + WS_Z);
  const bf16_t* WL = (const bf16_t*)(p.ws + WS_WLRU);
  bf16_t* LA = (bf16_t*)(p.ws + WS_LA);
  bf16_t* LU = (bf16_t*)(p.ws + WS_LU);
  const int ch0 = n * 64;
  {
    const float cw0 = p.in[28][(l * 4 + 0) * 512 + ch0 + lane];
    const float cw1 = p.in[28][(l * 4 + 1) * 512 + ch0 + lane];
    const float cw2 = p.in[28][(l * 4 + 2) * 512 + ch0 + lane];
    const float cw3 = p.in[28][(l * 4 + 3) * 512 + ch0 + lane];
    const float cb = p.in[29][l * 512 + ch0 + lane];
    const bf16_t* xcol = Z + (size_t)row0 * ZLD + ZC_LRX + ch0 + lane;
    const int t0 = wid * 16;
    auto ld = [&](int tl) -> float {
      int ts = tseq0 + tl;
      return (ts < 0 || ts >= T) ? 0.f : bf2f(xcol[(ptrdiff_t)tl * ZLD]);
    };
    float xm1 = ld(t0 - 1), x0 = ld(t0), x1 = ld(t0 + 1);
#pragma unroll
    for (int i = 0; i < 16; ++i) {
      float x2 = ld(t0 + i + 2);
      float xd = cw0 * xm1 + cw1 * x0 + cw2 * x1 + cw3 * x2 + cb;
      XDf[(t0 + i) * 64 + lane] = xd;
      XDb[(t0 + i) * LDT + lane] = f2bf(xd);
      xm1 = x0; x0 = x1; x1 = x2;
    }
  }
  __syncthreads();
  bf16x8 af[2];
#pragma unroll
  for (int ks = 0; ks < 2; ++ks) af[ks] = *(const bf16x8*)(XDb + (wid * 16 + fr) * LDT + ks * 32 + fq * 8);
#pragma unroll 1
  for (int dir = 0; dir < 2; ++dir) {
    const float* bav = (dir == 0 ? p.in[31] : p.in[36]) + l * 512 + ch0;
    const float* bxv = (dir == 0 ? p.in[33] : p.in[38]) + l * 512 + ch0;
    const float* lamv = (dir == 0 ? p.in[34] : p.in[39]) + l * 512 + ch0;
#pragma unroll
    for (int et = 0; et < 4; ++et) {
      f32x4 da = {0.f, 0.f, 0.f, 0.f}, dx = {0.f, 0.f, 0.f, 0.f};
#pragma unroll
      for (int ks = 0; ks < 2; ++ks) {
        bf16x8 wa = *(const bf16x8*)(WL + (size_t)((dir * 2 + 0) * 8 + n) * 4096 + (et * 16 + fr) * 64 + ks * 32 + fq * 8);
        bf16x8 wx = *(const bf16x8*)(WL + (size_t)((dir * 2 + 1) * 8 + n) * 4096 + (et * 16 + fr) * 64 + ks * 32 + fq * 8);
        da = MFMA16(af[ks], wa, da);
        dx = MFMA16(af[ks], wx, dx);
      }
      const int e = et * 16 + fr;
      const float ba_ = bav[e], bx_ = bxv[e];
      const float sp = log1pf(expf(-lamv[e]));
      float lav[4], uv[4];
#pragma unroll
      for (int i = 0; i < 4; ++i) {
        int tl = wid * 16 + fq * 4 + i;
        float rg = 1.f / (1.f + expf(-(da[i] + ba_)));
        float ig = 1.f / (1.f + expf(-(dx[i] + bx_)));
        float la = -8.f * rg * sp;
        lav[i] = la;
        uv[i] = sqrtf(-expm1f(2.f * la)) * (ig * XDf[tl * 64 + e]);
      }
      const size_t idx = (size_t)dir * 8388608 + ((size_t)chunk * 512 + ch0 + e) * 64 + wid * 16 + fq * 4;
      *(bf16x4*)(LA + idx) = pack4(lav[0], lav[1], lav[2], lav[3]);
      *(bf16x4*)(LU + idx) = pack4(uv[0], uv[1], uv[2], uv[3]);
    }
  }
  __syncthreads();
}

DI void lru_scan_witem(const P& p, int l, int bglob, int g, int lane) {
  const bool latent = bglob >= 32;
  const int T = latent ? 2048 : 256;
  const int rowbase = latent ? NCTX + (bglob - 32) * 2048 : bglob * 256;
  const int chunk0 = rowbase >> 6, nch = T >> 6;
  const int ch = g * 64 + lane;
  const bf16_t* LA = (const bf16_t*)(p.ws + WS_LA);
  const bf16_t* LU = (const bf16_t*)(p.ws + WS_LU);
  bf16_t* HF = (bf16_t*)(p.ws + WS_HF);
  const bf16_t* LG = (const bf16_t*)(p.ws + WS_LG);
  bf16_t* Y4 = (bf16_t*)(p.ws + WS_Y4);
  {
    float h = latent ? p.in[8][((bglob - 32) * 4 + l) * 512 + ch] : 0.f;
    bf16x8 ca[8], cu[8], na[8], nu[8];
    {
      const size_t b0 = ((size_t)chunk0 * 512 + ch) * 64;
#pragma unroll
      for (int q = 0; q < 8; ++q) { ca[q] = *(const bf16x8*)(LA + b0 + q * 8); cu[q] = *(const bf16x8*)(LU + b0 + q * 8); }
    }
    for (int cc = 0; cc < nch; ++cc) {
      const size_t cbase = ((size_t)(chunk0 + cc) * 512 + ch) * 64;
      const int cn = (cc + 1 < nch) ? cc + 1 : cc;
      const size_t nb = ((size_t)(chunk0 + cn) * 512 + ch) * 64;
#pragma unroll
      for (int q = 0; q < 8; ++q) { na[q] = *(const bf16x8*)(LA + nb + q * 8); nu[q] = *(const bf16x8*)(LU + nb + q * 8); }
#pragma unroll
      for (int q = 0; q < 8; ++q) {
        bf16x8 ho;
#pragma unroll
        for (int j = 0; j < 8; ++j) {
          float a = __expf(bfs2f(ca[q][j]));
          h = a * h + bfs2f(cu[q][j]);
          ho[j] = (short)f2bf(h);
        }
        *(bf16x8*)(HF + cbase + q * 8) = ho;
      }
#pragma unroll
      for (int q = 0; q < 8; ++q) { ca[q] = na[q]; cu[q] = nu[q]; }
    }
    if (!latent) p.out[O_LF + (size_t)(bglob * 4 + l) * 512 + ch] = h;
  }
  {
    float h = latent ? p.in[9][((bglob - 32) * 4 + l) * 512 + ch] : 0.f;
    const bf16_t* LAb = LA + 8388608;
    const bf16_t* LUb = LU + 8388608;
    bf16x8 ca[4], cu[4], chf[4], cg_[4], na[4], nu[4], nhf[4], ng[4];
    const int nb_ = 2 * nch;
    {
      const size_t b0 = ((size_t)(chunk0 + nch - 1) * 512 + ch) * 64 + 32;
#pragma unroll
      for (int q = 0; q < 4; ++q) {
        ca[q] = *(const bf16x8*)(LAb + b0 + q * 8); cu[q] = *(const bf16x8*)(LUb + b0 + q * 8);
        chf[q] = *(const bf16x8*)(HF + b0 + q * 8); cg_[q] = *(const bf16x8*)(LG + b0 + q * 8);
      }
    }
    for (int bi = 0; bi < nb_; ++bi) {
      const int chunk = nch - 1 - (bi >> 1), half = 1 - (bi & 1);
      const int bn = (bi + 1 < nb_) ? bi + 1 : bi;
      const int chunkn = nch - 1 - (bn >> 1), halfn = 1 - (bn & 1);
      const size_t nb = ((size_t)(chunk0 + chunkn) * 512 + ch) * 64 + halfn * 32;
#pragma unroll
      for (int q = 0; q < 4; ++q) {
        na[q] = *(const bf16x8*)(LAb + nb + q * 8); nu[q] = *(const bf16x8*)(LUb + nb + q * 8);
        nhf[q] = *(const bf16x8*)(HF + nb + q * 8); ng[q] = *(const bf16x8*)(LG + nb + q * 8);
      }
      bf16_t* yrow = Y4 + (size_t)(rowbase + chunk * 64 + half * 32) * 2048 + 1536 + ch;
#pragma unroll
      for (int q = 3; q >= 0; --q) {
#pragma unroll
        for (int j = 7; j >= 0; --j) {
          float a = __expf(bfs2f(ca[q][j]));
          h = a * h + bfs2f(cu[q][j]);
          float y = (bfs2f(chf[q][j]) + h) * bfs2f(cg_[q][j]);
          yrow[(size_t)(q * 8 + j) * 2048] = f2bf(y);
        }
      }
#pragma unroll
      for (int q = 0; q < 4; ++q) { ca[q] = na[q]; cu[q] = nu[q]; chf[q] = nhf[q]; cg_[q] = ng[q]; }
    }
    if (!latent) p.out[O_LB + (size_t)(bglob * 4 + l) * 512 + ch] = h;
  }
}

DI void phase_mixa(const P& p, int l, char* smem) {
  const int NITEMS = 512 + 2048;
  for (int it = blockIdx.x; it < NITEMS; it += gridDim.x) {
    int q = it;
    if (q < 512) { diff_item(p, l, true, q >> 7, (q >> 5) & 3, q & 31, smem); continue; }
    q -= 512;
    lru_gates_item(p, l, q >> 3, q & 7, smem);
  }
}
DI void phase_mixb(const P& p, int l, char* smem) {
  const int NITEMS = 72 + 4864;
  for (int it = blockIdx.x; it < NITEMS; it += gridDim.x) {
    int q = it;
    if (q < 72) {
      const int tid = otid(), lane = tid & 63, wid = tid >> 6;
      int bglob, g;
      if (q < 32) {
        if (wid == 0) { bglob = 32 + (q >> 3); g = q & 7; }
        else { int ci = q * 3 + wid - 1; bglob = ci >> 3; g = ci & 7; }
      } else {
        int ci = 96 + (q - 32) * 4 + wid;
        bglob = ci >> 3; g = ci & 7;
      }
      lru_scan_witem(p, l, bglob, g, lane);
      continue;
    }
    q -= 72;
    if (q < 1024) { ret_item(p, l, true, q >> 8, (q >> 5) & 7, q & 31, smem); continue; }
    q -= 1024;
    if (q < 1024) { na_item(p, l, q >> 8, (q >> 5) & 7, q & 31, smem); continue; }
    q -= 1024;
    if (q < 1024) { dense_item(p, q >> 5, (q >> 2) & 7, q & 3, smem); continue; }
    q -= 1024;
    if (q < 512) { diff_item(p, l, false, q >> 4, (q >> 2) & 3, q & 3, smem); continue; }
    q -= 512;
    if (q < 1024) { ret_item(p, l, false, q >> 5, (q >> 2) & 7, q & 3, smem); continue; }
    q -= 1024;
    ret_state_item(p, l, q >> 3, q & 7);
  }
}

#define XB_TMO 128
#define XB_XCNT(j) (256 + 64 * (j))
#define XB_XSUB(j) (1280 + 64 * (j))
#define XB_XGEN(j) (2304 + 64 * (j))
#define XB_TOP 3328
#define XB_TOPGEN 3392
#define XCD_BAR_WORDS 3456
#define XB_SPIN_CAP (1u << 18)
#define LAS __attribute__((address_space(3)))
DI unsigned xb_ld(unsigned* p) { return __hip_atomic_load(p, __ATOMIC_RELAXED, __HIP_MEMORY_SCOPE_AGENT); }
DI unsigned xb_add(unsigned* p, unsigned v) { return __hip_atomic_fetch_add(p, v, __ATOMIC_RELAXED, __HIP_MEMORY_SCOPE_AGENT); }
DI unsigned xb_xcc_id() { return (unsigned)__builtin_amdgcn_s_getreg((3 << 11) | 20) & 0xFu; }
#define XB_SPIN(cond, bar) do { unsigned _sp = 0; while (cond) { __builtin_amdgcn_s_sleep(1); \
    if ((++_sp & 255u) == 0u) { if (xb_ld(&(bar)[XB_TMO])) break; if (_sp > XB_SPIN_CAP) { atomicAdd(&(bar)[XB_TMO], 1u); break; } } } } while (0)
struct XcdBarrier { unsigned* bar; unsigned x; volatile LAS unsigned* st; };
DI XcdBarrier xcd_barrier_post(unsigned* bar, volatile LAS unsigned* st) {
  XcdBarrier b; b.bar = bar; b.x = xb_xcc_id(); b.st = st;
  if (threadIdx.x == 0) (void)xb_add(&bar[XB_XCNT(b.x)], 1u);
  return b;
}
DI void xcd_barrier_complete(unsigned* bar, unsigned x, unsigned& nloc, unsigned& nx) {
  const unsigned G = gridDim.x * gridDim.y * gridDim.z;
  unsigned sum, cnt, mine, sp = 0u;
  for (;;) {
    sum = 0u; cnt = 0u; mine = 0u;
#pragma unroll
    for (unsigned j = 0; j < 16; ++j) { const unsigned c = xb_ld(&bar[XB_XCNT(j)]); sum += c; cnt += (c > 0u) ? 1u : 0u; mine = (j == x) ? c : mine; }
    if (sum == G) break;
    __builtin_amdgcn_s_sleep(1);
    if ((++sp & 255u) == 0u) { if (xb_ld(&bar[XB_TMO])) break; if (sp > XB_SPIN_CAP) { atomicAdd(&bar[XB_TMO], 1u); break; } }
  }
  nloc = mine > 0u ? mine : 1u; nx = cnt > 0u ? cnt : 1u;
}
DI void xcd_barrier(const XcdBarrier& b) {
  asm volatile("s_waitcnt vmcnt(0)" ::: "memory");
  __syncthreads();
  if (threadIdx.x == 0) {
    unsigned* bar = b.bar;
    __builtin_amdgcn_s_waitcnt(0);
    unsigned nloc = b.st[0], nx = b.st[1];
    if (nloc == 0u) { xcd_barrier_complete(bar, b.x, nloc, nx); b.st[0] = nloc; b.st[1] = nx; }
    const unsigned old = xb_add(&bar[XB_XSUB(b.x)], 1u);
    const unsigned gen = old / nloc;
    if (old + 1u == (gen + 1u) * nloc) {
      __builtin_amdgcn_fence(__ATOMIC_RELEASE, "agent");
      asm volatile("s_waitcnt vmcnt(0)" ::: "memory");
      const unsigned og = xb_add(&bar[XB_TOP], 1u);
      const unsigned tg = og / nx;
      if (og + 1u == (tg + 1u) * nx) xb_add(&bar[XB_TOPGEN], 1u);
      else XB_SPIN(xb_ld(&bar[XB_TOPGEN]) == tg, bar);
      __builtin_amdgcn_fence(__ATOMIC_ACQUIRE, "agent");
      xb_add(&bar[XB_XGEN(b.x)], 1u);
      asm volatile("s_waitcnt vmcnt(0)" ::: "memory");
    } else {
      XB_SPIN(xb_ld(&bar[XB_XGEN(b.x)]) == gen, bar);
      __builtin_amdgcn_fence(__ATOMIC_ACQUIRE, "agent");
      asm volatile("s_waitcnt vmcnt(0)" ::: "memory");
    }
  }
  __syncthreads();
}

enum { PH_INIT = 0, PH_PRE0, PH_GIN, PH_MIXA, PH_MIXB, PH_MERGE, PH_OUT, PH_POSTMIX, PH_FF1, PH_FF2, PH_POSTFFN };

DI void run_phase(const P& p, int ph, int l, char* smem) {
  switch (ph) {
    case PH_INIT:
      phase_mod(p, smem);
      phase_convert(p, 0, smem);
      break;
    case PH_PRE0: phase_row(p, 0, 0); break;
    case PH_GIN: phase_gin(p, l, smem); break;
    case PH_MIXA: phase_mixa(p, l, smem); break;
    case PH_MIXB: phase_mixb(p, l, smem); break;
    case PH_MERGE: phase_merge(p, smem); break;
    case PH_OUT:
      phase_gemm_plain<0>((const bf16_t*)(p.ws + WS_H), 1024, (const bf16_t*)(p.ws + WS_WOUT), 1024, (void*)(p.ws + WS_Y), smem);
      break;
    case PH_POSTMIX: phase_row(p, l, 1); break;
    case PH_FF1:
      phase_gemm_plain<1>((const bf16_t*)(p.ws + WS_H), 1024, (const bf16_t*)(p.ws + WS_W1), 4096, (void*)(p.ws + WS_U), smem);
      break;
    case PH_FF2:
      phase_gemm_plain<0>((const bf16_t*)(p.ws + WS_U), 4096, (const bf16_t*)(p.ws + WS_W2), 1024, (void*)(p.ws + WS_Y), smem);
      break;
    case PH_POSTFFN:
      phase_row(p, l, 2);
      if (l < 3) phase_convert(p, l + 1, smem);
      break;
    default: break;
  }
}

DI void decode_step(int step, int& ph, int& l) {
  if (step < 2) { ph = step; l = 0; }
  else { int s = step - 2; l = s / 9; ph = PH_GIN + (s % 9); }
}
constexpr int NSTEPS = 38;

__global__ void __launch_bounds__(256, 2) hybrid_flow_mega(P p) {
  __shared__ __attribute__((aligned(16))) char smem[SMEM_BYTES];
  __shared__ uint4 xb_words;
  cg::grid_group grid = cg::this_grid();
  if (threadIdx.x == 0) xb_words = make_uint4(0u, 0u, 0u, 0u);
  __syncthreads();
  XcdBarrier xb = xcd_barrier_post((unsigned*)(p.ws + WS_BAR), (volatile LAS unsigned*)&xb_words);
  for (int step = 0; step < NSTEPS; ++step) {
    int ph, l;
    decode_step(step, ph, l);
#ifdef PROBE_DUP
    const int reps = (ph == PROBE_DUP) ? 2 : 1;
    for (int rep = 0; rep < reps; ++rep)
#endif
    run_phase(p, ph, l, smem);
#ifdef PROBE_CONV
    if (ph == PH_POSTFFN && l < 3) phase_convert(p, l + 1, smem);
#endif
    if (step == 0) grid.sync();
    else if (step + 1 < NSTEPS) xcd_barrier(xb);
#ifdef PROBE_SYNC
    if (step + 1 < NSTEPS) xcd_barrier(xb);
#endif
  }
}

#if !ONE_LAUNCH
__global__ void __launch_bounds__(256, 2) hybrid_flow_phase(P p, int ph, int l) {
  __shared__ __attribute__((aligned(16))) char smem[SMEM_BYTES];
  run_phase(p, ph, l, smem);
}
#endif

extern "C" void kernel_launch(void* const* d_in, const int* in_sizes, int n_in, void* d_out, int out_size, void* d_ws,
                              size_t ws_size, hipStream_t stream) {
  (void)in_sizes; (void)n_in; (void)out_size; (void)ws_size;
  P p{};
  for (int i = 0; i < 44; ++i) p.in[i] = (const float*)d_in[i];
  p.out = (float*)d_out;
  p.ws = (char*)d_ws;
#if ONE_LAUNCH
  static int grid_blocks = 0;
  if (!grid_blocks) {
    int dev = 0, cus = 0, per_cu = 0;
    hipGetDevice(&dev);
    hipDeviceGetAttribute(&cus, hipDeviceAttributeMultiprocessorCount, dev);
    hipOccupancyMaxActiveBlocksPerMultiprocessor(&per_cu, hybrid_flow_mega, 256, 0);
    if (per_cu < 1) per_cu = 1;
    if (per_cu > 2) per_cu = 2;
    grid_blocks = cus * per_cu;
  }
  (void)hipMemsetAsync((char*)d_ws + WS_BAR, 0, 16384, stream);
  void* args[] = {&p};
  hipError_t e = hipLaunchCooperativeKernel((void*)hybrid_flow_mega, dim3(grid_blocks), dim3(256), args, 0, stream);
  if (e != hipSuccess) fprintf(stderr, "cooperative launch failed: %s (grid %d)\n", hipGetErrorString(e), grid_blocks);
#else
  const int grid_blocks = 512;
  for (int step = 0; step < NSTEPS; ++step) {
    int ph, l;
    if (step < 2) { ph = step; l = 0; }
    else { int s = step - 2; l = s / 9; ph = PH_GIN + (s % 9); }
    hipLaunchKernelGGL(hybrid_flow_phase, dim3(grid_blocks), dim3(256), 0, stream, p, ph, l);
  }
#endif
}
```

Measured before the change: 8.416 ms.

## Rework GEMM phases with swizzled double-buffered LDS, bigger tiles, staged bf16 epilogues

The GEMM mainloop moves to a swizzled double-buffered LDS layout. A new 256x128 tile variant is used for the input, output and FFN projections, with grouped tile scheduling for L2 locality. Epilogues now stage results through LDS for coalesced bf16 writes, the Y buffer changes from fp32 to bf16, and RoPE uses fast sin/cos. The intent is to cut LDS bank conflicts, raise data reuse and reduce epilogue memory traffic, at the cost of more shared memory per block (possibly lower occupancy) and some precision loss from bf16 Y and fast math.

```diff
diff --git a/kernel.hip b/kernel.hip
--- a/kernel.hip
+++ b/kernel.hip
@@ -59,7 +59,7 @@
                  O_RB = 88080384, O_LF = 92274688, O_LB = 92340224;
 constexpr int VT_LAT = 4194304;
 
-constexpr int SMEM_BYTES = 59392;
+constexpr int SMEM_BYTES = 69632;
 
 DI int otid() {
   int t = threadIdx.x;
@@ -84,7 +84,7 @@
 DI float sigmoidf_(float x) { return 1.f / (1.f + __expf(-x)); }
 DI float gelu_tanh(float x) {
   float u = 0.7978845608028654f * (x + 0.044715f * x * x * x);
-  return 0.5f * x * (1.f + tanhf(u));
+  return x * sigmoidf_(2.f * u);
 }
 DI bf16x8 pack8(const f32x4& a, const f32x4& b) {
   u32x4 r = {pk2(a[0], a[1]), pk2(a[2], a[3]), pk2(b[0], b[1]), pk2(b[2], b[3])};
@@ -95,314 +95,379 @@
   return __builtin_bit_cast(bf16x4, r);
 }
 
+constexpr int GEMM_BUF_BYTES = 32768;
+DI int swz_off(int rr, int c4) {
+  int ob = rr * 64 + c4 * 16;
+  return ob ^ (((ob >> 9) & 1) << 5);
+}
 template <int NI>
 DI void gemm_mainloop(const bf16_t* __restrict__ A, int lda, const bf16_t* __restrict__ Bt, int ldb, int K, int row0,
-                      int col0, bf16_t* sA, bf16_t* sB, f32x4 (&acc)[4][NI]) {
+                      int col0, char* smem, f32x4 (&acc)[4][NI]) {
   const int tid = otid(), lane = tid & 63, wid = tid >> 6;
   const int wm = wid >> 1, wn = wid & 1, fr = lane & 15, fq = lane >> 4;
-  const bf16_t* Ag = A + (size_t)row0 * lda;
-  const bf16_t* Bg = Bt + (size_t)col0 * ldb;
+  const int c4 = tid & 3, kh = (tid >> 3) & 1;
+  const int srow = ((tid >> 4) << 1) + ((tid >> 2) & 1);
+  const int gk = (kh * 4 + c4) * 8;
+  const int soff = ((srow >> 4) * 2 + kh) * 1024 + swz_off(srow & 15, c4);
+  const bf16_t* Ag = A + (size_t)(row0 + srow) * lda + gk;
+  const bf16_t* Bg = Bt + (size_t)(col0 + srow) * ldb + gk;
+  const int aoff = wm * 8192 + swz_off(fr, fq);
+  const int boff = 16384 + wn * NI * 2048 + swz_off(fr, fq);
   u32x4 ra[4], rb[NI];
 #pragma unroll
-  for (int i = 0; i < 4; ++i) {
-    int id = tid + i * 256, r = id >> 3, c = (id & 7) * 8;
-    ra[i] = *(const u32x4*)(Ag + (size_t)r * lda + c);
-  }
-#pragma unroll
-  for (int i = 0; i < NI; ++i) {
-    int id = tid + i * 256, r = id >> 3, c = (id & 7) * 8;
-    rb[i] = *(const u32x4*)(Bg + (size_t)r * ldb + c);
-  }
-#pragma unroll
-  for (int i = 0; i < 4; ++i) {
-    int id = tid + i * 256, r = id >> 3, c = (id & 7) * 8;
-    *(u32x4*)(sA + r * LDT + c) = ra[i];
-  }
-#pragma unroll
-  for (int i = 0; i < NI; ++i) {
-    int id = tid + i * 256, r = id >> 3, c = (id & 7) * 8;
-    *(u32x4*)(sB + r * LDT + c) = rb[i];
-  }
+  for (int i = 0; i < 4; ++i) ra[i] = *(const u32x4*)(Ag + (size_t)(i * 32) * lda);
+#pragma unroll
+  for (int i = 0; i < NI; ++i) rb[i] = *(const u32x4*)(Bg + (size_t)(i * 32) * ldb);
+#pragma unroll
+  for (int i = 0; i < 4; ++i) *(u32x4*)(smem + soff + i * 4096) = ra[i];
+#pragma unroll
+  for (int i = 0; i < NI; ++i) *(u32x4*)(smem + 16384 + soff + i * 4096) = rb[i];
   __syncthreads();
-  for (int k0 = 0; k0 < K; k0 += 64) {
-    const bool more = (k0 + 64) < K;
+  const int nk = K >> 6;
+  for (int kt = 0; kt < nk; ++kt) {
+    const bool more = (kt + 1) < nk;
     if (more) {
-#pragma unroll
-      for (int i = 0; i < 4; ++i) {
-        int id = tid + i * 256, r = id >> 3, c = (id & 7) * 8;
-        ra[i] = *(const u32x4*)(Ag + (size_t)r * lda + k0 + 64 + c);
-      }
-#pragma unroll
-      for (int i = 0; i < NI; ++i) {
-        int id = tid + i * 256, r = id >> 3, c = (id & 7) * 8;
-        rb[i] = *(const u32x4*)(Bg + (size_t)r * ldb + k0 + 64 + c);
-      }
-    }
+      const int k1 = (kt + 1) * 64;
+#pragma unroll
+      for (int i = 0; i < 4; ++i) ra[i] = *(const u32x4*)(Ag + (size_t)(i * 32) * lda + k1);
+#pragma unroll
+      for (int i = 0; i < NI; ++i) rb[i] = *(const u32x4*)(Bg + (size_t)(i * 32) * ldb + k1);
+    }
+    asm volatile("" ::: "memory");
+    const char* sb = smem + (kt & 1) * GEMM_BUF_BYTES;
 #pragma unroll
     for (int ks = 0; ks < 2; ++ks) {
       bf16x8 af[4], bfr[NI];
 #pragma unroll
-      for (int mi = 0; mi < 4; ++mi) af[mi] = *(const bf16x8*)(sA + (wm * 64 + mi * 16 + fr) * LDT + ks * 32 + fq * 8);
-#pragma unroll
-      for (int ni = 0; ni < NI; ++ni) bfr[ni] = *(const bf16x8*)(sB + (wn * NI * 16 + ni * 16 + fr) * LDT + ks * 32 + fq * 8);
+      for (int mi = 0; mi < 4; ++mi) af[mi] = *(const bf16x8*)(sb + aoff + mi * 2048 + ks * 1024);
+#pragma unroll
+      for (int ni = 0; ni < NI; ++ni) bfr[ni] = *(const bf16x8*)(sb + boff + ni * 2048 + ks * 1024);
 #pragma unroll
       for (int mi = 0; mi < 4; ++mi)
 #pragma unroll
-        for (int ni = 0; ni < NI; ++ni) acc[mi][ni] = MFMA16(af[mi], bfr[ni], acc[mi][ni]);
+        for (int ni = 0; ni < NI; ++ni) acc[mi][ni] = MFMA16(bfr[ni], af[mi], acc[mi][ni]);
+    }
+    __builtin_amdgcn_sched_barrier(0);
+    if (more) {
+      char* db = smem + ((kt + 1) & 1) * GEMM_BUF_BYTES;
+#pragma unroll
+      for (int i = 0; i < 4; ++i) *(u32x4*)(db + soff + i * 4096) = ra[i];
+#pragma unroll
+      for (int i = 0; i < NI; ++i) *(u32x4*)(db + 16384 + soff + i * 4096) = rb[i];
     }
     __syncthreads();
+  }
+}
+
+DI void zero_acc(f32x4 (&acc)[4][4]) {
+#pragma unroll
+  for (int mi = 0; mi < 4; ++mi)
+#pragma unroll
+    for (int ni = 0; ni < 4; ++ni) acc[mi][ni] = f32x4{0.f, 0.f, 0.f, 0.f};
+}
+DI bool tile_sched(int iter, int tmt, int ntn, int& tm, int& tn) {
+  const int G = gridDim.x, b = blockIdx.x;
+  if ((G & 63) == 0 && (ntn & 7) == 0 && (tmt & 7) == 0) {
+    const int groups = G >> 6, xg = b % groups, j = b / groups;
+    const int srows = tmt >> 3;
+    const int s = iter * groups + xg, nsuper = srows * (ntn >> 3);
+    if (s >= nsuper) return false;
+    tm = (s % srows) * 8 + (j & 7);
+    tn = (s / srows) * 8 + (j >> 3);
+    return true;
+  }
+  const int id = b + iter * G;
+  if (id >= tmt * ntn) return false;
+  tm = id % tmt;
+  tn = id / tmt;
+  return true;
+}
+
+constexpr int G2_STAGE = 24576;
+DI void zero_acc2(f32x4 (&acc)[8][4]) {
+#pragma unroll
+  for (int mi = 0; mi < 8; ++mi)
+#pragma unroll
+    for (int ni = 0; ni < 4; ++ni) acc[mi][ni] = f32x4{0.f, 0.f, 0.f, 0.f};
+}
+DI void gemm2_mainloop(const bf16_t* __restrict__ A, int lda, const bf16_t* __restrict__ Bt, int ldb, int K, int row0,
+                       int col0, char* smem, f32x4 (&acc)[8][4]) {
+  const int tid = otid(), lane = tid & 63, wid = tid >> 6;
+  const int wm = wid >> 1, wn = wid & 1, fr = lane & 15, fq = lane >> 4;
+  const int c4 = tid & 3, srow = tid >> 2;
+  const int soff = (srow >> 4) * 1024 + swz_off(srow & 15, c4);
+  const bf16_t* Ag = A + (size_t)(row0 + srow) * lda + c4 * 8;
+  const bf16_t* Bg = Bt + (size_t)(col0 + srow) * ldb + c4 * 8;
+  const int aoff = wm * 8192 + swz_off(fr, fq);
+  const int boff = 16384 + wn * 4096 + swz_off(fr, fq);
+  u32x4 ra[4], rb[2];
+#pragma unroll
+  for (int i = 0; i < 4; ++i) ra[i] = *(const u32x4*)(Ag + (size_t)(i * 64) * lda);
+#pragma unroll
+  for (int i = 0; i < 2; ++i) rb[i] = *(const u32x4*)(Bg + (size_t)(i * 64) * ldb);
+#pragma unroll
+  for (int i = 0; i < 4; ++i) *(u32x4*)(smem + soff + i * 4096) = ra[i];
+#pragma unroll
+  for (int i = 0; i < 2; ++i) *(u32x4*)(smem + 16384 + soff + i * 4096) = rb[i];
+  __syncthreads();
+  const int nk = K >> 5;
+  for (int kt = 0; kt < nk; ++kt) {
+    const bool more = (kt + 1) < nk;
     if (more) {
-#pragma unroll
-      for (int i = 0; i < 4; ++i) {
-        int id = tid + i * 256, r = id >> 3, c = (id & 7) * 8;
-        *(u32x4*)(sA + r * LDT + c) = ra[i];
-      }
-#pragma unroll
-      for (int i = 0; i < NI; ++i) {
-        int id = tid + i * 256, r = id >> 3, c = (id & 7) * 8;
-        *(u32x4*)(sB + r * LDT + c) = rb[i];
-      }
-      __syncthreads();
-    }
-  }
-}
-
-DI void zero_acc(f32x4 (&acc)[4][4]) {
-#pragma unroll
-  for (int mi = 0; mi < 4; ++mi)
-#pragma unroll
-    for (int ni = 0; ni < 4; ++ni) acc[mi][ni] = f32x4{0.f, 0.f, 0.f, 0.f};
-}
-DI void tile_of(int id, int ntn, int& tm, int& tn) {
-  int band = id / (16 * ntn), rem = id % (16 * ntn);
-  tm = band * 16 + (rem & 15);
-  tn = rem >> 4;
-}
-
-DI void epi_in(const P& p, int l, int row0, int col0, f32x4 (&acc)[4][4]) {
+      const int k1 = (kt + 1) * 32;
+#pragma unroll
+      for (int i = 0; i < 4; ++i) ra[i] = *(const u32x4*)(Ag + (size_t)(i * 64) * lda + k1);
+#pragma unroll
+      for (int i = 0; i < 2; ++i) rb[i] = *(const u32x4*)(Bg + (size_t)(i * 64) * ldb + k1);
+    }
+    asm volatile("" ::: "memory");
+    const char* sb = smem + (kt & 1) * G2_STAGE;
+    bf16x8 bfr[4];
+#pragma unroll
+    for (int ni = 0; ni < 4; ++ni) bfr[ni] = *(const bf16x8*)(sb + boff + ni * 1024);
+#pragma unroll
+    for (int mi = 0; mi < 8; ++mi) {
+      bf16x8 af = *(const bf16x8*)(sb + aoff + mi * 1024);
+#pragma unroll
+      for (int ni = 0; ni < 4; ++ni) acc[mi][ni] = MFMA16(bfr[ni], af, acc[mi][ni]);
+    }
+    __builtin_amdgcn_sched_barrier(0);
+    if (more) {
+      char* db = smem + ((kt + 1) & 1) * G2_STAGE;
+#pragma unroll
+      for (int i = 0; i < 4; ++i) *(u32x4*)(db + soff + i * 4096) = ra[i];
+#pragma unroll
+      for (int i = 0; i < 2; ++i) *(u32x4*)(db + 16384 + soff + i * 4096) = rb[i];
+    }
+    __syncthreads();
+  }
+}
+
+constexpr int CST_B = 272;
+constexpr int CST_T = 528;
+template <int MI, int NI, class F>
+DI void stage_rowmajor(char* smem, f32x4 (&acc)[MI][NI], int wm, int wn, int fr, int fq, F&& tf) {
+#pragma unroll
+  for (int mi = 0; mi < MI; ++mi)
+#pragma unroll
+    for (int ni = 0; ni < NI; ++ni) {
+      f32x4 v = tf(acc[mi][ni]);
+      *(bf16x4*)(smem + (wm * MI * 16 + mi * 16 + fr) * CST_B + (wn * NI * 16 + ni * 16 + fq * 4) * 2) = pack4(v[0], v[1], v[2], v[3]);
+      if (ni == NI - 1) __builtin_amdgcn_sched_barrier(0);
+    }
+}
+template <int MI, int NI, class F>
+DI void stage_transposed(char* smem, f32x4 (&acc)[MI][NI], int wm, int wn, int fr, int fq, F&& tf) {
+#pragma unroll
+  for (int mi = 0; mi < MI; ++mi)
+#pragma unroll
+    for (int ni = 0; ni < NI; ++ni) {
+      f32x4 v = tf(acc[mi][ni]);
+      char* base = smem + (wn * NI * 16 + ni * 16 + fq * 4) * CST_T + (wm * MI * 16 + mi * 16 + fr) * 2;
+      *(bf16_t*)(base) = f2bf(v[0]);
+      *(bf16_t*)(base + CST_T) = f2bf(v[1]);
+      *(bf16_t*)(base + 2 * CST_T) = f2bf(v[2]);
+      *(bf16_t*)(base + 3 * CST_T) = f2bf(v[3]);
+      if (ni == NI - 1) __builtin_amdgcn_sched_barrier(0);
+    }
+}
+template <int LINES, int CPL, int STRIDE, class D>
+DI void writeout(const char* smem, int tid, D&& dst) {
+#pragma unroll 4
+  for (int j = 0; j < LINES * CPL / 256; ++j) {
+    const int id = tid + j * 256, line = id / CPL, c = id % CPL;
+    u32x4 v = *(const u32x4*)(smem + line * STRIDE + c * 16);
+    *(u32x4*)dst(line, c) = v;
+  }
+}
+
+DI void stage_rowmajor_rope(char* smem, f32x4 (&acc)[8][4], int wm, int wn, int fr, int fq, int rtok) {
+  float inv[4];
+#pragma unroll
+  for (int i = 0; i < 4; ++i) inv[i] = exp2f(-(float)(fq * 4 + i) * 0.8304820237218406f);
+#pragma unroll
+  for (int mi = 0; mi < 8; ++mi) {
+    const int t = (rtok + mi * 16 - NCTX) & 2047;
+    const float gr = (float)(t >> 6), gc = (float)(t & 63);
+    f32x4 o0, o1, o2, o3;
+#pragma unroll
+    for (int i = 0; i < 4; ++i) {
+      const float sr = __sinf(gr * inv[i]), cr = __cosf(gr * inv[i]);
+      const float sc = __sinf(gc * inv[i]), cc = __cosf(gc * inv[i]);
+      const float a0 = acc[mi][0][i], a1 = acc[mi][1][i], a2 = acc[mi][2][i], a3 = acc[mi][3][i];
+      o0[i] = a0 * cr - a1 * sr;
+      o1[i] = a1 * cr + a0 * sr;
+      o2[i] = a2 * cc - a3 * sc;
+      o3[i] = a3 * cc + a2 * sc;
+    }
+    char* base = smem + (wm * 128 + mi * 16 + fr) * CST_B + (wn * 64 + fq * 4) * 2;
+    *(bf16x4*)(base) = pack4(o0[0], o0[1], o0[2], o0[3]);
+    *(bf16x4*)(base + 32) = pack4(o1[0], o1[1], o1[2], o1[3]);
+    *(bf16x4*)(base + 64) = pack4(o2[0], o2[1], o2[2], o2[3]);
+    *(bf16x4*)(base + 96) = pack4(o3[0], o3[1], o3[2], o3[3]);
+    __builtin_amdgcn_sched_barrier(0);
+  }
+}
+
+DI void epi_in(const P& p, int l, int row0, int col0, f32x4 (&acc)[8][4], char* smem) {
   const int tid_ = otid(), lane = tid_ & 63, wid = tid_ >> 6, wm = wid >> 1, wn = wid & 1, fr = lane & 15, fq = lane >> 4;
   const int seg = col0 >> 9;
   const bool ctx = row0 < NCTX;
-  bf16_t* Z = (bf16_t*)(p.ws + WS_Z);
-  const int rbase = row0 + wm * 64;
-  const int cseg0 = (col0 & 511) + wn * 64;
-
-  if (!ctx && (seg == 3 || seg == 4)) {
-    const float inv = powf(10000.f, -(float)fr * (1.f / 16.f));
-#pragma unroll
-    for (int mi = 0; mi < 4; ++mi)
-#pragma unroll
-      for (int i = 0; i < 4; ++i) {
-        int r = rbase + mi * 16 + fq * 4 + i;
-        int t = (r - NCTX) & 2047;
-        float gr = (float)(t >> 6), gc = (float)(t & 63);
-        float sr, cr, sc, cc;
-        sincosf(gr * inv, &sr, &cr);
-        sincosf(gc * inv, &sc, &cc);
-        float a0 = acc[mi][0][i], a1 = acc[mi][1][i], a2 = acc[mi][2][i], a3 = acc[mi][3][i];
-        acc[mi][0][i] = a0 * cr - a1 * sr;
-        acc[mi][1][i] = a1 * cr + a0 * sr;
-        acc[mi][2][i] = a2 * cc - a3 * sc;
-        acc[mi][3][i] = a3 * cc + a2 * sc;
-      }
-  }
-
-  int zc = -1, tf = 0;
-  bf16_t* VT = nullptr;
-  switch (seg) {
-    case 0: zc = ZC_NAQ; break;
-    case 1: zc = ZC_NAK; break;
-    case 2: VT = (bf16_t*)(p.ws + WS_VTNA); break;
-    case 3: zc = ZC_DFQ; break;
-    case 4: zc = ZC_DFK; break;
-    case 5: VT = (bf16_t*)(p.ws + WS_VTDF); break;
-    case 6: zc = ZC_RTQ; break;
-    case 7: zc = ZC_RTK; tf = 4; break;
-    case 8: VT = (bf16_t*)(p.ws + WS_VTRT); break;
-    case 9: zc = ZC_RTG; tf = 1; break;
-    case 10: zc = ZC_LRX; break;
-    case 11: break;
-    default: break;
-  }
   if (seg >= 12) {
     bf16_t* GF = (bf16_t*)(p.ws + WS_GF);
-    const int k = (seg - 12) >> 1, tn = ((col0 - 6144) & 1023) >> 7, tm = row0 >> 7;
-    bf16_t* dst = GF + ((((size_t)k * 128 + tm) * 8 + tn) * 256 + tid_) * 64;
-#pragma unroll
-    for (int mi = 0; mi < 4; ++mi)
+    const int k = (seg - 12) >> 1, tn = ((col0 - 6144) & 1023) >> 7, tm = row0 >> 8;
+    bf16_t* dst = GF + (((size_t)k * 64 + tm) * 8 + tn) * 32768 + tid_ * 4;
+#pragma unroll
+    for (int mi = 0; mi < 8; ++mi)
 #pragma unroll
       for (int ni = 0; ni < 4; ++ni)
-        *(bf16x4*)(dst + (mi * 4 + ni) * 4) = pack4(sigmoidf_(acc[mi][ni][0]), sigmoidf_(acc[mi][ni][1]), sigmoidf_(acc[mi][ni][2]), sigmoidf_(acc[mi][ni][3]));
+        *(bf16x4*)(dst + (mi * 4 + ni) * 1024) = pack4(sigmoidf_(acc[mi][ni][0]), sigmoidf_(acc[mi][ni][1]), sigmoidf_(acc[mi][ni][2]), sigmoidf_(acc[mi][ni][3]));
     return;
   }
-
-  if (zc >= 0) {
-#pragma unroll
-    for (int mi = 0; mi < 4; ++mi)
-#pragma unroll
-      for (int ni = 0; ni < 4; ++ni)
-#pragma unroll
-        for (int i = 0; i < 4; ++i) {
-          int r = rbase + mi * 16 + fq * 4 + i;
-          int c = cseg0 + ni * 16 + fr;
-          float v = acc[mi][ni][i];
-          if (tf == 1) v = v * sigmoidf_(v);
-          else if (tf == 2) v = gelu_tanh(v);
-          else if (tf == 3) v = sigmoidf_(v);
-          else if (tf == 4) v = v * 0.125f;
-          Z[(size_t)r * ZLD + zc + c] = f2bf(v);
-        }
-  }
-  if (VT != nullptr || (seg == 7 && ctx)) {
-    bf16_t* T_ = (seg == 7) ? (bf16_t*)(p.ws + WS_KTRT) : VT;
-    const float scl = (seg == 7) ? 0.125f : 1.f;
-#pragma unroll
-    for (int mi = 0; mi < 4; ++mi)
-#pragma unroll
-      for (int ni = 0; ni < 4; ++ni) {
-        int r0 = rbase + mi * 16 + fq * 4;
-        int c = cseg0 + ni * 16 + fr;
-        size_t idx;
-        if (r0 < NCTX) {
-          int b = r0 >> 8, t = r0 & 255;
-          idx = ((size_t)(b * 512 + c)) * 256 + t;
-        } else {
-          int rr = r0 - NCTX, b = rr >> 11, t = rr & 2047;
-          idx = (size_t)VT_LAT + ((size_t)(b * 512 + c)) * 2048 + t;
-        }
-        *(bf16x4*)(T_ + idx) = pack4(acc[mi][ni][0] * scl, acc[mi][ni][1] * scl, acc[mi][ni][2] * scl, acc[mi][ni][3] * scl);
-      }
-  }
-  if (seg == 11) {
-    bf16_t* LG = (bf16_t*)(p.ws + WS_LG);
-#pragma unroll
-    for (int mi = 0; mi < 4; ++mi)
-#pragma unroll
-      for (int ni = 0; ni < 4; ++ni) {
-        int r0 = rbase + mi * 16 + fq * 4;
-        int c = cseg0 + ni * 16 + fr;
-        size_t idx = ((size_t)(r0 >> 6) * 512 + c) * 64 + (r0 & 63);
-        *(bf16x4*)(LG + idx) = pack4(gelu_tanh(acc[mi][ni][0]), gelu_tanh(acc[mi][ni][1]), gelu_tanh(acc[mi][ni][2]), gelu_tanh(acc[mi][ni][3]));
-      }
-  }
+  const int ctile = col0 & 511;
+  const int cseg0 = ctile + wn * 64;
+  const int rtok = row0 + wm * 128 + fr;
   if (ctx && (seg == 1 || seg == 2 || seg == 4 || seg == 5)) {
     float* out = p.out;
 #pragma unroll
-    for (int mi = 0; mi < 4; ++mi)
-#pragma unroll
-      for (int ni = 0; ni < 4; ++ni)
-#pragma unroll
-        for (int i = 0; i < 4; ++i) {
-          int r = rbase + mi * 16 + fq * 4 + i;
-          int c = cseg0 + ni * 16 + fr;
-          int b = r >> 8, t = r & 255;
-          size_t off;
-          if (seg == 1 || seg == 2) {
-            int h = c >> 6, d = c & 63;
-            off = (seg == 1 ? O_NAK : O_NAV) + ((((size_t)(b * 4 + l) * 8 + h) * 256 + t) * 64 + d);
-          } else if (seg == 4) {
-            int comp = c >> 8, h = (c >> 6) & 3, d = c & 63;
-            off = O_DFK + (((((size_t)(b * 4 + l) * 2 + comp) * 4 + h) * 256 + t) * 64 + d);
-          } else {
-            int h = c >> 7, d = c & 127;
-            off = O_DFV + ((((size_t)(b * 4 + l) * 4 + h) * 256 + t) * 128 + d);
-          }
-          out[off] = acc[mi][ni][i];
-        }
+    for (int mi = 0; mi < 8; ++mi) {
+      const int r = rtok + mi * 16, b = r >> 8, t = r & 255;
+      size_t off;
+      if (seg == 1 || seg == 2) {
+        const int h = cseg0 >> 6;
+        off = (seg == 1 ? O_NAK : O_NAV) + (((size_t)(b * 4 + l) * 8 + h) * 256 + t) * 64;
+      } else if (seg == 4) {
+        const int comp = cseg0 >> 8, h = (cseg0 >> 6) & 3;
+        off = O_DFK + ((((size_t)(b * 4 + l) * 2 + comp) * 4 + h) * 256 + t) * 64;
+      } else {
+        const int h = cseg0 >> 7;
+        off = O_DFV + (((size_t)(b * 4 + l) * 4 + h) * 256 + t) * 128 + (cseg0 & 127);
+      }
+#pragma unroll
+      for (int ni = 0; ni < 4; ++ni) *(f32x4*)(out + off + ni * 16 + fq * 4) = acc[mi][ni];
+      __builtin_amdgcn_sched_barrier(0);
+    }
+  }
+  auto tf_none = [](const f32x4& a) -> f32x4 { return a; };
+  auto tf_scale = [](const f32x4& a) -> f32x4 { return f32x4{a[0] * 0.125f, a[1] * 0.125f, a[2] * 0.125f, a[3] * 0.125f}; };
+  auto tf_silu = [](const f32x4& a) -> f32x4 { return f32x4{a[0] * sigmoidf_(a[0]), a[1] * sigmoidf_(a[1]), a[2] * sigmoidf_(a[2]), a[3] * sigmoidf_(a[3])}; };
+  auto tf_gelu = [](const f32x4& a) -> f32x4 { return f32x4{gelu_tanh(a[0]), gelu_tanh(a[1]), gelu_tanh(a[2]), gelu_tanh(a[3])}; };
+  const bool rowmajor = !(seg == 2 || seg == 5 || seg == 8 || seg == 11);
+  if (rowmajor) {
+    int zc;
+    switch (seg) {
+      case 0: zc = ZC_NAQ; break;
+      case 1: zc = ZC_NAK; break;
+      case 3: zc = ZC_DFQ; break;
+      case 4: zc = ZC_DFK; break;
+      case 6: zc = ZC_RTQ; break;
+      case 7: zc = ZC_RTK; break;
+      case 9: zc = ZC_RTG; break;
+      default: zc = ZC_LRX; break;
+    }
+    if (!ctx && (seg == 3 || seg == 4)) stage_rowmajor_rope(smem, acc, wm, wn, fr, fq, rtok);
+    else if (seg == 7) stage_rowmajor<8, 4>(smem, acc, wm, wn, fr, fq, tf_scale);
+    else if (seg == 9) stage_rowmajor<8, 4>(smem, acc, wm, wn, fr, fq, tf_silu);
+    else stage_rowmajor<8, 4>(smem, acc, wm, wn, fr, fq, tf_none);
+    __syncthreads();
+    bf16_t* zb = (bf16_t*)(p.ws + WS_Z) + (size_t)row0 * ZLD + zc + ctile;
+    writeout<256, 16, CST_B>(smem, tid_, [&](int line, int c) { return zb + (size_t)line * ZLD + c * 8; });
+    __syncthreads();
+  }
+  if (!rowmajor || (seg == 7 && ctx)) {
+    if (seg == 7) stage_transposed<8, 4>(smem, acc, wm, wn, fr, fq, tf_scale);
+    else if (seg == 11) stage_transposed<8, 4>(smem, acc, wm, wn, fr, fq, tf_gelu);
+    else stage_transposed<8, 4>(smem, acc, wm, wn, fr, fq, tf_none);
+    __syncthreads();
+    if (seg == 11) {
+      bf16_t* lg = (bf16_t*)(p.ws + WS_LG) + ((size_t)(row0 >> 6) * 512 + ctile) * 64;
+      writeout<128, 32, CST_T>(smem, tid_, [&](int line, int c) { return lg + ((size_t)(c >> 3) * 512 + line) * 64 + (c & 7) * 8; });
+    } else {
+      bf16_t* tb = (bf16_t*)(p.ws + (seg == 2 ? WS_VTNA : seg == 5 ? WS_VTDF : seg == 8 ? WS_VTRT : WS_KTRT));
+      int T;
+      if (ctx) { T = 256; tb += ((size_t)((row0 >> 8) * 512 + ctile)) * 256 + (row0 & 255); }
+      else { const int rr = row0 - NCTX; T = 2048; tb += (size_t)VT_LAT + ((size_t)((rr >> 11) * 512 + ctile)) * 2048 + (rr & 2047); }
+      writeout<128, 32, CST_T>(smem, tid_, [&](int line, int c) { return tb + (size_t)line * T + c * 8; });
+    }
+    __syncthreads();
   }
 }
 
 DI void phase_gin(const P& p, int l, char* smem) {
-  bf16_t* sA = (bf16_t*)smem;
-  bf16_t* sB = sA + 128 * LDT;
   const bf16_t* A = (const bf16_t*)(p.ws + WS_H);
   const bf16_t* Bt = (const bf16_t*)(p.ws + WS_WIN);
-  const int ntn = 80, total = 128 * ntn;
-  for (int id = blockIdx.x; id < total; id += gridDim.x) {
+  for (int it = 0;; ++it) {
     int tm, tn;
-    tile_of(id, ntn, tm, tn);
-    f32x4 acc[4][4];
-    zero_acc(acc);
-    gemm_mainloop<4>(A, 1024, Bt, 1024, 1024, tm * 128, tn * 128, sA, sB, acc);
-    epi_in(p, l, tm * 128, tn * 128, acc);
+    if (!tile_sched(it, 64, 80, tm, tn)) break;
+    f32x4 acc[8][4];
+    zero_acc2(acc);
+    gemm2_mainloop(A, 1024, Bt, 1024, 1024, tm * 256, tn * 128, smem, acc);
+    epi_in(p, l, tm * 256, tn * 128, acc, smem);
   }
 }
 
 DI void phase_merge(const P& p, char* smem) {
-  bf16_t* sA = (bf16_t*)smem;
-  bf16_t* sB = sA + 128 * LDT;
   const bf16_t* Y4 = (const bf16_t*)(p.ws + WS_Y4);
   const bf16_t* WB = (const bf16_t*)(p.ws + WS_WBR);
   const bf16_t* GF = (const bf16_t*)(p.ws + WS_GF);
   bf16_t* G = (bf16_t*)(p.ws + WS_H);
   const int tid_ = otid(), lane = tid_ & 63, wid = tid_ >> 6, wm = wid >> 1, wn = wid & 1, fr = lane & 15, fq = lane >> 4;
-  const int ntn = 16, total = 128 * ntn;
-  for (int id = blockIdx.x; id < total; id += gridDim.x) {
+  for (int it = 0;; ++it) {
     int tm, t64;
-    tile_of(id, ntn, tm, t64);
+    if (!tile_sched(it, 128, 16, tm, t64)) break;
     const int row0 = tm * 128, col0 = t64 * 64;
     f32x4 o[4][2];
 #pragma unroll
     for (int mi = 0; mi < 4; ++mi) { o[mi][0] = f32x4{0.f, 0.f, 0.f, 0.f}; o[mi][1] = f32x4{0.f, 0.f, 0.f, 0.f}; }
 #pragma unroll 1
     for (int k = 0; k < 4; ++k) {
-      const bf16_t* gsrc = GF + ((((size_t)k * 128 + tm) * 8 + (t64 >> 1)) * 256 + (wm * 2 + (t64 & 1)) * 64 + lane) * 64 + wn * 8;
-      bf16x8 gq[4];
-#pragma unroll
-      for (int mi = 0; mi < 4; ++mi) gq[mi] = *(const bf16x8*)(gsrc + mi * 16);
+      const bf16_t* gsrc = GF + (((size_t)k * 64 + (tm >> 1)) * 8 + (t64 >> 1)) * 32768 + (((tm & 1) * 2 + (t64 & 1)) * 64 + lane) * 4 +
+                           ((wm * 4) * 4 + wn * 2) * 1024;
+      bf16x4 gq[4][2];
+#pragma unroll
+      for (int mi = 0; mi < 4; ++mi) { gq[mi][0] = *(const bf16x4*)(gsrc + (mi * 4) * 1024); gq[mi][1] = *(const bf16x4*)(gsrc + (mi * 4 + 1) * 1024); }
       f32x4 acc[4][2];
 #pragma unroll
       for (int mi = 0; mi < 4; ++mi) { acc[mi][0] = f32x4{0.f, 0.f, 0.f, 0.f}; acc[mi][1] = f32x4{0.f, 0.f, 0.f, 0.f}; }
-      gemm_mainloop<2>(Y4 + k * 512, 2048, WB + k * 512, 2048, 512, row0, col0, sA, sB, acc);
+      gemm_mainloop<2>(Y4 + k * 512, 2048, WB + k * 512, 2048, 512, row0, col0, smem, acc);
 #pragma unroll
       for (int mi = 0; mi < 4; ++mi)
 #pragma unroll
         for (int nj = 0; nj < 2; ++nj)
 #pragma unroll
-          for (int i = 0; i < 4; ++i) o[mi][nj][i] += bfs2f(gq[mi][nj * 4 + i]) * acc[mi][nj][i];
-    }
-#pragma unroll
-    for (int mi = 0; mi < 4; ++mi)
-#pragma unroll
-      for (int nj = 0; nj < 2; ++nj)
-#pragma unroll
-        for (int i = 0; i < 4; ++i) {
-          int r = row0 + wm * 64 + mi * 16 + fq * 4 + i;
-          int c = col0 + wn * 32 + nj * 16 + fr;
-          G[(size_t)r * 1024 + c] = f2bf(o[mi][nj][i]);
-        }
+          for (int i = 0; i < 4; ++i) o[mi][nj][i] += bfs2f(gq[mi][nj][i]) * acc[mi][nj][i];
+    }
+    stage_rowmajor<4, 2>(smem, o, wm, wn, fr, fq, [](const f32x4& a) { return a; });
+    __syncthreads();
+    bf16_t* gb = G + (size_t)row0 * 1024 + col0;
+    writeout<128, 8, CST_B>(smem, tid_, [&](int line, int c) { return gb + (size_t)line * 1024 + c * 8; });
+    __syncthreads();
   }
 }
 
 template <int MODE>
-DI void phase_gemm_plain(const bf16_t* A, int K, const bf16_t* Bt, int N, void* outp, char* smem) {
-  bf16_t* sA = (bf16_t*)smem;
-  bf16_t* sB = sA + 128 * LDT;
+DI void phase_gemm_plain(const bf16_t* A, int K, const bf16_t* Bt, int N, bf16_t* outp, char* smem) {
   const int tid_ = otid(), lane = tid_ & 63, wid = tid_ >> 6, wm = wid >> 1, wn = wid & 1, fr = lane & 15, fq = lane >> 4;
-  const int ntn = N / 128, total = 128 * ntn;
-  for (int id = blockIdx.x; id < total; id += gridDim.x) {
+  const int ntn = N / 128;
+  for (int it = 0;; ++it) {
     int tm, tn;
-    tile_of(id, ntn, tm, tn);
-    const int row0 = tm * 128, col0 = tn * 128;
-    f32x4 acc[4][4];
-    zero_acc(acc);
-    gemm_mainloop<4>(A, K, Bt, K, K, row0, col0, sA, sB, acc);
-#pragma unroll
-    for (int mi = 0; mi < 4; ++mi)
-#pragma unroll
-      for (int ni = 0; ni < 4; ++ni)
-#pragma unroll
-        for (int i = 0; i < 4; ++i) {
-          int r = row0 + wm * 64 + mi * 16 + fq * 4 + i;
-          int c = col0 + wn * 64 + ni * 16 + fr;
-          float v = acc[mi][ni][i];
-          if (MODE == 0) {
-            ((float*)outp)[(size_t)r * N + c] = v;
-          } else {
-            v = fmaxf(v, 0.f);
-            ((bf16_t*)outp)[(size_t)r * N + c] = f2bf(v * v);
-          }
-        }
+    if (!tile_sched(it, 64, ntn, tm, tn)) break;
+    const int row0 = tm * 256, col0 = tn * 128;
+    f32x4 acc[8][4];
+    zero_acc2(acc);
+    gemm2_mainloop(A, K, Bt, K, K, row0, col0, smem, acc);
+    stage_rowmajor<8, 4>(smem, acc, wm, wn, fr, fq, [](const f32x4& a) {
+      f32x4 v = a;
+      if (MODE == 1) {
+        v[0] = fmaxf(v[0], 0.f); v[1] = fmaxf(v[1], 0.f); v[2] = fmaxf(v[2], 0.f); v[3] = fmaxf(v[3], 0.f);
+        v[0] *= v[0]; v[1] *= v[1]; v[2] *= v[2]; v[3] *= v[3];
+      }
+      return v;
+    });
+    __syncthreads();
+    bf16_t* ob = outp + (size_t)row0 * N + col0;
+    writeout<256, 16, CST_B>(smem, tid_, [&](int line, int c) { return ob + (size_t)line * N + c * 8; });
+    __syncthreads();
   }
 }
 
@@ -546,14 +611,15 @@
   const float* MOD = (const float*)(p.ws + WS_MOD);
   float* X = p.out;
   bf16_t* H = (bf16_t*)(p.ws + WS_H);
-  const float* Y = (const float*)(p.ws + WS_Y);
+  const bf16_t* Y = (const bf16_t*)(p.ws + WS_Y);
   const bool from_inputs = (mode == 0 || (mode == 1 && l == 0));
   auto xsrc = [&](int r) -> const float* {
     return from_inputs ? ((r < NCTX) ? (p.in[0] + (size_t)r * D) : (p.in[1] + (size_t)(r - NCTX) * D)) : (X + (size_t)r * D);
   };
   int rb = blockIdx.x;
   if (rb >= 4096) return;
-  float4 xn[4], yn[4];
+  float4 xn[4];
+  bf16x4 yn[4];
   {
     const int r = rb * 4 + wid;
     const float* xs = xsrc(r);
@@ -561,7 +627,7 @@
     for (int j = 0; j < 4; ++j) xn[j] = *(const float4*)(xs + j * 256 + lane * 4);
     if (mode != 0) {
 #pragma unroll
-      for (int j = 0; j < 4; ++j) yn[j] = *(const float4*)(Y + (size_t)r * D + j * 256 + lane * 4);
+      for (int j = 0; j < 4; ++j) yn[j] = *(const bf16x4*)(Y + (size_t)r * D + j * 256 + lane * 4);
     }
   }
   for (; rb < 4096; rb += gridDim.x) {
@@ -569,7 +635,7 @@
     const int mi = r < NCTX ? 0 : 1 + ((r - NCTX) >> 11);
     float4 xv[4], yv[4];
 #pragma unroll
-    for (int j = 0; j < 4; ++j) { xv[j] = xn[j]; yv[j] = yn[j]; }
+    for (int j = 0; j < 4; ++j) { xv[j] = xn[j]; yv[j] = make_float4(bfs2f(yn[j][0]), bfs2f(yn[j][1]), bfs2f(yn[j][2]), bfs2f(yn[j][3])); }
     {
       const int rbn = (rb + (int)gridDim.x < 4096) ? rb + (int)gridDim.x : rb;
       const int rn = rbn * 4 + wid;
@@ -578,7 +644,7 @@
       for (int j = 0; j < 4; ++j) xn[j] = *(const float4*)(xs + j * 256 + lane * 4);
       if (mode != 0) {
 #pragma unroll
-        for (int j = 0; j < 4; ++j) yn[j] = *(const float4*)(Y + (size_t)rn * D + j * 256 + lane * 4);
+        for (int j = 0; j < 4; ++j) yn[j] = *(const bf16x4*)(Y + (size_t)rn * D + j * 256 + lane * 4);
       }
     }
     if (mode != 0) {
@@ -722,6 +788,7 @@
   for (int j = 0; j < ntiles; ++j) {
     const int jn = (j + 1 < ntiles) ? j + 1 : j;
     gload(jn);
+    asm volatile("" ::: "memory");
     const bf16_t* sK = smem + (j & 1) * ATT_BUF;
     const bf16_t* sV = sK + 64 * LDT;
     f32x4 S[4];
@@ -1287,14 +1354,14 @@
     case PH_MIXB: phase_mixb(p, l, smem); break;
     case PH_MERGE: phase_merge(p, smem); break;
     case PH_OUT:
-      phase_gemm_plain<0>((const bf16_t*)(p.ws + WS_H), 1024, (const bf16_t*)(p.ws + WS_WOUT), 1024, (void*)(p.ws + WS_Y), smem);
+      phase_gemm_plain<0>((const bf16_t*)(p.ws + WS_H), 1024, (const bf16_t*)(p.ws + WS_WOUT), 1024, (bf16_t*)(p.ws + WS_Y), smem);
       break;
     case PH_POSTMIX: phase_row(p, l, 1); break;
     case PH_FF1:
-      phase_gemm_plain<1>((const bf16_t*)(p.ws + WS_H), 1024, (const bf16_t*)(p.ws + WS_W1), 4096, (void*)(p.ws + WS_U), smem);
+      phase_gemm_plain<1>((const bf16_t*)(p.ws + WS_H), 1024, (const bf16_t*)(p.ws + WS_W1), 4096, (bf16_t*)(p.ws + WS_U), smem);
       break;
     case PH_FF2:
-      phase_gemm_plain<0>((const bf16_t*)(p.ws + WS_U), 4096, (const bf16_t*)(p.ws + WS_W2), 1024, (void*)(p.ws + WS_Y), smem);
+      phase_gemm_plain<0>((const bf16_t*)(p.ws + WS_U), 4096, (const bf16_t*)(p.ws + WS_W2), 1024, (bf16_t*)(p.ws + WS_Y), smem);
       break;
     case PH_POSTFFN:
       phase_row(p, l, 2);
```

Measured after the change: 7.809 ms. -7.2%, faster.
